# Kernel tuning notes

Measured on AMD Instinct MI355X. Metric: run time of the kernel, lower is better.

The kernel has to match this reference:

```python
"""Two layers of a hybrid diffusion / flow-matching backbone, run for a context pass and a denoising pass that share every weight.

Each layer is ONE adaLN-modulated, RMS-pre-normalised mixer sub-layer with a gated residual add. Four token mixers run in parallel on the same modulated input, and their columns come from a single combined input projection:
  A  short gated convolution (LFM2 style): B * conv3(C * x), centred depthwise width-3.
  B  grouped-query attention (4 q heads, 2 kv heads, head dim 64) with per-head RMS-normalised q/k and 2-D axial rotary positions.
  C  bidirectional multi-scale retention (4 heads, chunkwise-recurrent form, chunk 128). Each direction has its own learned decays and the two directions are summed.
  D  differential attention (4 heads, half-dim 32) with a learned lambda, per-head RMSNorm and a (1 - lambda_init) factor.
Every branch output is multiplied by its own SiLU gate path, projected to D_MODEL, and merged with per-channel sigmoid gates computed from the input. One output projection follows.

Context tokens form an un-noised prefix of the same trunk. They are modulated by c_ctx, read only context tokens, and carry no position. Latent tokens are modulated by c. They attend in one softmax to all context keys plus all latent keys, and their retention scans start from the final context states of the matching direction. The convolution treats context and latent tokens as separate sequences.

Inputs:
  x_prompt (BATCH, SEQ, D_MODEL) context tokens of new requests
  x_sample (DEC_BATCH, DEC_SEQ, D_MODEL) noisy latent tokens, grid row = t // GRID_W, col = t % GRID_W
  cache_gqa_k / cache_gqa_v (DEC_BATCH, DEPTH, PAST_LEN, GQA_KV_HEADS, GQA_HEAD_DIM)
  cache_diff_k (DEC_BATCH, DEPTH, PAST_LEN, DIFF_HEADS, 2, DIFF_HEAD_DIM)
  cache_diff_v (DEC_BATCH, DEPTH, PAST_LEN, DIFF_HEADS, 2*DIFF_HEAD_DIM)
  state_ret (DEC_BATCH, DEPTH, 2[fwd,bwd], RET_HEADS, RET_KEY_DIM, RET_VAL_DIM)
  c (DEC_BATCH, D_MODEL) and c_ctx (D_MODEL,) conditioning, followed by the weights.

Returns the tuple (y_prompt, y_sample, new_cache_gqa_k, new_cache_gqa_v, new_cache_diff_k, new_cache_diff_v, new_state_ret):
  y_prompt (BATCH, SEQ, D_MODEL)
  y_sample (DEC_BATCH, DEC_SEQ, D_MODEL)
  new_cache_gqa_k / new_cache_gqa_v (BATCH, DEPTH, SEQ, GQA_KV_HEADS, GQA_HEAD_DIM)
  new_cache_diff_k (BATCH, DEPTH, SEQ, DIFF_HEADS, 2, DIFF_HEAD_DIM)
  new_cache_diff_v (BATCH, DEPTH, SEQ, DIFF_HEADS, 2*DIFF_HEAD_DIM)
  new_state_ret (BATCH, DEPTH, 2, RET_HEADS, RET_KEY_DIM, RET_VAL_DIM)
"""
import math
import jax, jax.numpy as jnp
from jax import lax
import numpy as np

D_MODEL = 1024
BATCH = 32
SEQ = 256
DEPTH = 2
DEC_BATCH = 8
DEC_SEQ = 4096
PAST_LEN = 512

GRID_W = 64
N_BRANCH = 4
BRANCH_W = 256
CONV_W = 3
GQA_HEADS = 4
GQA_KV_HEADS = 2
GQA_GROUP = GQA_HEADS // GQA_KV_HEADS
GQA_HEAD_DIM = 64
RET_HEADS = 4
RET_KEY_DIM = 64
RET_VAL_DIM = 64
RET_CHUNK = 128
DIFF_HEADS = 4
DIFF_HEAD_DIM = 32
Q_BLOCK = 128
ROPE_THETA = 10000.0
EPS = 1e-6
GQA_Q_W = GQA_HEADS * GQA_HEAD_DIM
GQA_KV_W = GQA_KV_HEADS * GQA_HEAD_DIM
RET_QK_W = RET_HEADS * RET_KEY_DIM
RET_V_W = RET_HEADS * RET_VAL_DIM
DIFF_QK_W = DIFF_HEADS * 2 * DIFF_HEAD_DIM
DIFF_V_W = DIFF_HEADS * 2 * DIFF_HEAD_DIM
IN_WIDTHS = (
    BRANCH_W, BRANCH_W, BRANCH_W, BRANCH_W,
    GQA_Q_W, GQA_KV_W, GQA_KV_W, BRANCH_W,
    RET_QK_W, RET_QK_W, RET_V_W, BRANCH_W,
    DIFF_QK_W, DIFF_QK_W, DIFF_V_W, BRANCH_W,
)
IN_W = sum(IN_WIDTHS)


def split_points():
    return [int(s) for s in np.cumsum(IN_WIDTHS)[:-1]]


def rms_norm(x, gain=None):
    xf = x.astype(jnp.float32)
    y = xf * lax.rsqrt(jnp.mean(xf * xf, axis=-1, keepdims=True) + EPS)
    if gain is not None:
        y = y * gain.astype(jnp.float32)
    return y.astype(x.dtype)


def axial_rope_tables(n_tokens, head_dim):
    rows = n_tokens // GRID_W
    row = jnp.repeat(jnp.arange(rows, dtype=jnp.float32), GRID_W)
    col = jnp.tile(jnp.arange(GRID_W, dtype=jnp.float32), rows)
    n_axis = head_dim // 4
    inv_freq = ROPE_THETA ** (-jnp.arange(n_axis, dtype=jnp.float32) / n_axis)
    ang = jnp.concatenate([row[:, None] * inv_freq, col[:, None] * inv_freq], axis=-1)
    return jnp.cos(ang), jnp.sin(ang)


def apply_rope(x, cos, sin):
    half = x.shape[-1] // 2
    shape = (1, x.shape[1]) + (1,) * (x.ndim - 3) + (half,)
    cos = cos.reshape(shape).astype(x.dtype)
    sin = sin.reshape(shape).astype(x.dtype)
    x1, x2 = x[..., :half], x[..., half:]
    return jnp.concatenate([x1 * cos - x2 * sin, x1 * sin + x2 * cos], axis=-1)


def map_query_blocks(fn, q):
    B, T = q.shape[:2]
    nb = T // Q_BLOCK
    qb = jnp.moveaxis(q.reshape((B, nb, Q_BLOCK) + q.shape[2:]), 1, 0)
    out = lax.map(fn, qb)
    return jnp.moveaxis(out, 0, 1).reshape((B, T) + out.shape[3:])


def gqa_attention(q, k, v):
    scale = GQA_HEAD_DIM ** -0.5

    def block(qb):
        s = jnp.einsum("bqhgd,bshd->bhgqs", qb, k).astype(jnp.float32) * scale
        p = jax.nn.softmax(s, axis=-1).astype(v.dtype)
        return jnp.einsum("bhgqs,bshd->bqhgd", p, v)

    return map_query_blocks(block, q)


def diff_attention(q, k, v, lam):
    scale = DIFF_HEAD_DIM ** -0.5

    def block(qb):
        s = jnp.einsum("bqhcd,bshcd->bhcqs", qb, k).astype(jnp.float32) * scale
        p = jax.nn.softmax(s, axis=-1)
        a = (p[:, :, 0] - lam * p[:, :, 1]).astype(v.dtype)
        return jnp.einsum("bhqs,bshe->bqhe", a, v)

    return map_query_blocks(block, q)


def short_conv_mixer(b_gate, c_gate, u, conv_w):
    g = c_gate * u
    gp = jnp.pad(g, ((0, 0), (1, 1), (0, 0)))
    y = gp[:, :-2] * conv_w[0] + gp[:, 1:-1] * conv_w[1] + gp[:, 2:] * conv_w[2]
    return b_gate * y


def retention_chunkwise(q, k, v, log_gamma, s0):
    """Chunkwise-recurrent retention S_n = gamma S_{n-1} + k_n^T v_n, o_n = q_n S_n.
    q, k: (B, T, H, dk); v: (B, T, H, dv); log_gamma: (H,); s0: (B, H, dk, dv).
    Returns o (B, T, H, dv) float32 and the final state (B, H, dk, dv)."""
    B, T, H, _ = q.shape
    dv = v.shape[-1]
    n_chunks = T // RET_CHUNK
    pos = jnp.arange(RET_CHUNK, dtype=jnp.float32)
    lg = log_gamma.astype(jnp.float32)
    rel = pos[:, None] - pos[None, :]
    decay_mask = jnp.where(rel >= 0, jnp.exp(lg[:, None, None] * jnp.maximum(rel, 0.0)), 0.0)
    q_decay = jnp.exp(lg[None, :] * (pos[:, None] + 1.0))
    k_decay = jnp.exp(lg[None, :] * (RET_CHUNK - 1.0 - pos[:, None]))
    chunk_decay = jnp.exp(lg * RET_CHUNK)

    def to_chunks(a):
        a = a.astype(jnp.float32)
        return jnp.moveaxis(a.reshape(B, n_chunks, RET_CHUNK, H, a.shape[-1]), 1, 0)

    def step(S, blk):
        qc, kc, vc = blk
        scores = jnp.einsum("bihd,bjhd->bhij", qc, kc) * decay_mask
        o = jnp.einsum("bhij,bjhe->bihe", scores, vc)
        o = o + jnp.einsum("bihd,bhde->bihe", qc, S) * q_decay[None, :, :, None]
        S = S * chunk_decay[None, :, None, None] + jnp.einsum(
            "bjhd,bjhe->bhde", kc * k_decay[None, :, :, None], vc)
        return S, o

    s_final, o = lax.scan(step, s0.astype(jnp.float32), (to_chunks(q), to_chunks(k), to_chunks(v)))
    o = jnp.moveaxis(o, 0, 1).reshape(B, T, H, dv)
    return o, s_final


def mixer_sublayer(h, p, lambda_init, rope_gqa, rope_diff, cached):
    """h: (B, T, D) modulated normalised tokens.
    cached=None: context path (tokens read only themselves, no position); returns (out, context tensors).
    cached=(gqa_k, gqa_v, diff_k, diff_v, ret_state): latent path reading the context tensors; returns (out, None)."""
    latent = cached is not None
    B, T, _ = h.shape
    z = h @ p["w_in"]
    (a_bg, a_cg, a_in, a_gate, g_q, g_k, g_v, g_gate,
     r_q, r_k, r_v, r_gate, d_q, d_k, d_v, d_gate) = jnp.split(z, split_points(), axis=-1)

    y_a = short_conv_mixer(a_bg, a_cg, a_in, p["conv_w"])

    gq = rms_norm(g_q.reshape(B, T, GQA_KV_HEADS, GQA_GROUP, GQA_HEAD_DIM), p["gqa_q_gain"])
    gk = rms_norm(g_k.reshape(B, T, GQA_KV_HEADS, GQA_HEAD_DIM), p["gqa_k_gain"])
    gv = g_v.reshape(B, T, GQA_KV_HEADS, GQA_HEAD_DIM)
    if latent:
        gq = apply_rope(gq, *rope_gqa)
        gk_all = jnp.concatenate([cached[0].astype(gk.dtype), apply_rope(gk, *rope_gqa)], axis=1)
        gv_all = jnp.concatenate([cached[1].astype(gv.dtype), gv], axis=1)
    else:
        gk_all, gv_all = gk, gv
    y_b = gqa_attention(gq, gk_all, gv_all).reshape(B, T, GQA_Q_W)

    rq = r_q.reshape(B, T, RET_HEADS, RET_KEY_DIM)
    rk = r_k.reshape(B, T, RET_HEADS, RET_KEY_DIM) * (RET_KEY_DIM ** -0.5)
    rv = r_v.reshape(B, T, RET_HEADS, RET_VAL_DIM)
    log_g = jax.nn.log_sigmoid(p["ret_decay"].astype(jnp.float32))
    if latent:
        s_fwd, s_bwd = cached[4][:, 0], cached[4][:, 1]
    else:
        s_fwd = s_bwd = jnp.zeros((B, RET_HEADS, RET_KEY_DIM, RET_VAL_DIM), jnp.float32)
    o_f, sf_new = retention_chunkwise(rq, rk, rv, log_g[0], s_fwd)
    o_b, sb_new = retention_chunkwise(jnp.flip(rq, 1), jnp.flip(rk, 1), jnp.flip(rv, 1), log_g[1], s_bwd)
    o_r = (o_f + jnp.flip(o_b, 1)).astype(h.dtype)
    y_c = rms_norm(o_r).reshape(B, T, RET_V_W)

    dq = d_q.reshape(B, T, DIFF_HEADS, 2, DIFF_HEAD_DIM)
    dk = d_k.reshape(B, T, DIFF_HEADS, 2, DIFF_HEAD_DIM)
    dv = d_v.reshape(B, T, DIFF_HEADS, 2 * DIFF_HEAD_DIM)
    lam_p = p["diff_lambda"].astype(jnp.float32)
    lam = jnp.exp(jnp.sum(lam_p[0] * lam_p[1])) - jnp.exp(jnp.sum(lam_p[2] * lam_p[3])) + lambda_init
    if latent:
        dq = apply_rope(dq, *rope_diff)
        dk_all = jnp.concatenate([cached[2].astype(dk.dtype), apply_rope(dk, *rope_diff)], axis=1)
        dv_all = jnp.concatenate([cached[3].astype(dv.dtype), dv], axis=1)
    else:
        dk_all, dv_all = dk, dv
    o_d = diff_attention(dq, dk_all, dv_all, lam)
    y_d = (rms_norm(o_d, p["diff_norm_gain"]) * (1.0 - lambda_init)).reshape(B, T, DIFF_V_W)

    branches = (y_a * jax.nn.silu(a_gate), y_b * jax.nn.silu(g_gate),
                y_c * jax.nn.silu(r_gate), y_d * jax.nn.silu(d_gate))
    gates = jax.nn.sigmoid(h @ p["w_mgate"])
    merged = None
    for i, y in enumerate(branches):
        term = gates[..., i * D_MODEL:(i + 1) * D_MODEL] * (y @ p["w_branch"][i])
        merged = term if merged is None else merged + term
    out = merged @ p["w_out"]
    if latent:
        return out, None
    ret_state = jnp.stack([sf_new, sb_new], axis=1).astype(h.dtype)
    return out, (gk, gv, dk, dv, ret_state)


def adaln_params(cond, w_ada_l, b_ada_l):
    mod = jax.nn.silu(cond) @ w_ada_l + b_ada_l
    return jnp.split(mod, 3, axis=-1)


def setup_inputs(seed: int = 0) -> dict:
    key = jax.random.key(seed)
    ks = jax.random.split(key, 24)
    f32 = jnp.float32

    def nrm(k, shape, s):
        return s * jax.random.normal(k, shape, f32)

    ret_logit = jnp.log(2.0 ** (5.0 + jnp.arange(RET_HEADS, dtype=f32)) - 1.0)
    return {
        "x_prompt": nrm(ks[0], (BATCH, SEQ, D_MODEL), 1.0),
        "x_sample": nrm(ks[1], (DEC_BATCH, DEC_SEQ, D_MODEL), 1.0),
        "cache_gqa_k": nrm(ks[2], (DEC_BATCH, DEPTH, PAST_LEN, GQA_KV_HEADS, GQA_HEAD_DIM), 1.0),
        "cache_gqa_v": nrm(ks[3], (DEC_BATCH, DEPTH, PAST_LEN, GQA_KV_HEADS, GQA_HEAD_DIM), 1.0),
        "cache_diff_k": nrm(ks[4], (DEC_BATCH, DEPTH, PAST_LEN, DIFF_HEADS, 2, DIFF_HEAD_DIM), 1.0),
        "cache_diff_v": nrm(ks[5], (DEC_BATCH, DEPTH, PAST_LEN, DIFF_HEADS, 2 * DIFF_HEAD_DIM), 1.0),
        "state_ret": nrm(ks[6], (DEC_BATCH, DEPTH, 2, RET_HEADS, RET_KEY_DIM, RET_VAL_DIM), 0.5),
        "c": nrm(ks[7], (DEC_BATCH, D_MODEL), 1.0),
        "c_ctx": nrm(ks[8], (D_MODEL,), 1.0),
        "w_ada": nrm(ks[9], (DEPTH, D_MODEL, 3 * D_MODEL), 0.3 * D_MODEL ** -0.5),
        "b_ada": nrm(ks[10], (DEPTH, 3 * D_MODEL), 0.01),
        "norm_gain": 1.0 + nrm(ks[11], (DEPTH, D_MODEL), 0.05),
        "w_in": nrm(ks[12], (DEPTH, D_MODEL, IN_W), D_MODEL ** -0.5),
        "conv_w": nrm(ks[13], (DEPTH, CONV_W, BRANCH_W), CONV_W ** -0.5),
        "gqa_q_gain": 1.0 + nrm(ks[14], (DEPTH, GQA_HEAD_DIM), 0.05),
        "gqa_k_gain": 1.0 + nrm(ks[15], (DEPTH, GQA_HEAD_DIM), 0.05),
        "ret_decay": ret_logit + nrm(ks[16], (DEPTH, 2, RET_HEADS), 0.1),
        "diff_lambda": nrm(ks[17], (DEPTH, 4, DIFF_HEAD_DIM), 0.1),
        "diff_norm_gain": 1.0 + nrm(ks[18], (DEPTH, 2 * DIFF_HEAD_DIM), 0.05),
        "w_branch": nrm(ks[19], (DEPTH, N_BRANCH, BRANCH_W, D_MODEL), BRANCH_W ** -0.5),
        "w_mgate": nrm(ks[20], (DEPTH, D_MODEL, N_BRANCH * D_MODEL), D_MODEL ** -0.5),
        "w_out": nrm(ks[21], (DEPTH, D_MODEL, D_MODEL), D_MODEL ** -0.5),
        "final_gain": 1.0 + nrm(ks[22], (D_MODEL,), 0.05),
    }


def reference(x_prompt, x_sample, cache_gqa_k, cache_gqa_v, cache_diff_k, cache_diff_v, state_ret,
              c, c_ctx, w_ada, b_ada, norm_gain, w_in, conv_w, gqa_q_gain, gqa_k_gain, ret_decay,
              diff_lambda, diff_norm_gain, w_branch, w_mgate, w_out, final_gain):
    n_lat = x_sample.shape[1]
    rope_gqa = axial_rope_tables(n_lat, GQA_HEAD_DIM)
    rope_diff = axial_rope_tables(n_lat, DIFF_HEAD_DIM)
    xp, xs = x_prompt, x_sample
    ctx_lists = ([], [], [], [], [])
    for l in range(DEPTH):
        p = dict(w_in=w_in[l], conv_w=conv_w[l], gqa_q_gain=gqa_q_gain[l], gqa_k_gain=gqa_k_gain[l],
                 ret_decay=ret_decay[l], diff_lambda=diff_lambda[l], diff_norm_gain=diff_norm_gain[l],
                 w_branch=w_branch[l], w_mgate=w_mgate[l], w_out=w_out[l])
        lambda_init = 0.8 - 0.6 * math.exp(-0.3 * l)
        shift, scale, gate = adaln_params(c_ctx, w_ada[l], b_ada[l])
        h = rms_norm(xp, norm_gain[l]) * (1.0 + scale) + shift
        out, ctx_tensors = mixer_sublayer(h, p, lambda_init, None, None, None)
        xp = xp + gate * out
        for lst, t in zip(ctx_lists, ctx_tensors):
            lst.append(t)
        shift, scale, gate = adaln_params(c, w_ada[l], b_ada[l])
        h = rms_norm(xs, norm_gain[l]) * (1.0 + scale[:, None]) + shift[:, None]
        cached = (cache_gqa_k[:, l], cache_gqa_v[:, l], cache_diff_k[:, l], cache_diff_v[:, l], state_ret[:, l])
        out, _ = mixer_sublayer(h, p, lambda_init, rope_gqa, rope_diff, cached)
        xs = xs + gate[:, None] * out
    y_prompt = rms_norm(xp, final_gain)
    y_sample = rms_norm(xs, final_gain)
    new_cache_gqa_k = jnp.stack(ctx_lists[0], axis=1)
    new_cache_gqa_v = jnp.stack(ctx_lists[1], axis=1)
    new_cache_diff_k = jnp.stack(ctx_lists[2], axis=1)
    new_cache_diff_v = jnp.stack(ctx_lists[3], axis=1)
    new_state_ret = jnp.stack(ctx_lists[4], axis=1)
    return (y_prompt, y_sample, new_cache_gqa_k, new_cache_gqa_v, new_cache_diff_k, new_cache_diff_v, new_state_ret)
```

## Files before the change

### kernel.hip

```cpp
#include <hip/hip_runtime.h>
#include <hip/hip_bf16.h>
#include <hip/hip_cooperative_groups.h>
#include <cstdio>
namespace cg = cooperative_groups;

typedef unsigned short u16;
using bf16x8 = __attribute__((ext_vector_type(8))) short;
using f32x16 = __attribute__((ext_vector_type(16))) float;
using u32x4 = __attribute__((ext_vector_type(4))) unsigned;
using u32x2 = __attribute__((ext_vector_type(2))) unsigned;

#define DI __device__ __forceinline__
#define MFMA32(a, b, c) __builtin_amdgcn_mfma_f32_32x32x16_bf16((a), (b), (c), 0, 0, 0)

#ifndef REP_A1
#define REP_A1 1
#endif
#ifndef REP_B2
#define REP_B2 1
#endif
#ifndef PIPE_C
#define PIPE_C true
#endif
constexpr int DM = 1024;
constexpr int INW = 3840;
constexpr int MC = 8192;
constexpr int MT = 40960;
constexpr int NKL = 4608;
constexpr int LSTR = 72;
constexpr float EPSN = 1e-6f;
constexpr int SMEM_BYTES = 2 * 2 * 128 * LSTR * 2;

constexpr size_t OUT_GK = 41943040ull;
constexpr size_t OUT_GV = 44040192ull;
constexpr size_t OUT_DK = 46137344ull;
constexpr size_t OUT_DV = 50331648ull;
constexpr size_t OUT_ST = 54525952ull;

struct Params {
  const float *x_prompt, *x_sample, *cache_gk, *cache_gv, *cache_dk, *cache_dv, *state_ret, *c, *c_ctx, *w_ada, *b_ada,
      *norm_gain, *w_in, *conv_w, *q_gain, *k_gain, *ret_decay, *diff_lambda, *diff_gain, *w_branch, *w_mgate, *w_out, *final_gain;
  float* out;
  u16 *WinT, *WgT, *WbT, *WoT;
  float* mod;
  float* rope;
  u16 *H, *Z, *KG, *VtG, *KD, *VtD, *VtGc, *VtDc, *VtRc, *VtRl;
  float* U;
  u16* SinT;
  u16* Y;
  unsigned* bar;
};

typedef float f32x2 __attribute__((ext_vector_type(2)));
typedef __bf16 bf16x2_t __attribute__((ext_vector_type(2)));
DI unsigned pack2(float a, float b) {
  const f32x2 v = {a, b};
  return __builtin_bit_cast(unsigned, __builtin_convertvector(v, bf16x2_t));
}
DI u16 f2bf(float a) { return (u16)(pack2(a, 0.f) & 0xffffu); }
DI float bflo(unsigned v) { return __uint_as_float(v << 16); }
DI float bfhi(unsigned v) { return __uint_as_float(v & 0xffff0000u); }
DI float silu_f(float x) { return x / (1.f + __expf(-x)); }
DI float sigmoid_f(float x) { return 1.f / (1.f + __expf(-x)); }
DI f32x16 zero16() { f32x16 z; _Pragma("unroll") for (int i = 0; i < 16; ++i) z[i] = 0.f; return z; }
DI int otid() { int t = (int)__builtin_amdgcn_workitem_id_x(); asm volatile("" : "+v"(t)); return t; }
DI int vblock() { const int b = (int)blockIdx.x, g = (int)gridDim.x; return ((g & 7) == 0) ? (b & 7) * (g >> 3) + (b >> 3) : b; }
DI size_t tix(int r, int k, int ksl) { return ((size_t)((r >> 7) * ksl + (k >> 5)) << 12) + ((r & 127) << 5) + (k & 31); }
#define XB_TMO      128
#define XB_XCNT(j)  (256  + 64 * (j))
#define XB_XSUB(j)  (1280 + 64 * (j))
#define XB_XGEN(j)  (2304 + 64 * (j))
#define XB_TOP      3328
#define XB_TOPGEN   3392
#define XCD_BAR_WORDS 3456
#define XB_SPIN_CAP (1u << 18)
#define LAS __attribute__((address_space(3)))

__device__ __forceinline__ unsigned xb_ld(unsigned* p)              { return __hip_atomic_load(p, __ATOMIC_RELAXED, __HIP_MEMORY_SCOPE_AGENT); }
__device__ __forceinline__ unsigned xb_add(unsigned* p, unsigned v) { return __hip_atomic_fetch_add(p, v, __ATOMIC_RELAXED, __HIP_MEMORY_SCOPE_AGENT); }
__device__ __forceinline__ unsigned xb_xcc_id() { return (unsigned)__builtin_amdgcn_s_getreg((3 << 11) | 20) & 0xFu; }
#define XB_SPIN(cond, bar) do { unsigned _sp = 0; while (cond) { __builtin_amdgcn_s_sleep(1); \
    if ((++_sp & 255u) == 0u) { if (xb_ld(&(bar)[XB_TMO])) break; if (_sp > XB_SPIN_CAP) { atomicAdd(&(bar)[XB_TMO], 1u); break; } } } } while (0)

struct XcdBarrier {
    unsigned* bar; unsigned x;
    volatile LAS unsigned* st;
};

__device__ __forceinline__ XcdBarrier xcd_barrier_post(unsigned* bar, volatile LAS unsigned* st) {
    XcdBarrier b; b.bar = bar; b.x = xb_xcc_id(); b.st = st;
    if (threadIdx.x == 0) (void)xb_add(&bar[XB_XCNT(b.x)], 1u);
    return b;
}
__device__ __forceinline__ void xcd_barrier_complete(unsigned* bar, unsigned x, unsigned& nloc, unsigned& nx) {
    const unsigned G = gridDim.x * gridDim.y * gridDim.z;
    unsigned sum, cnt, mine, sp = 0u;
    for (;;) {
        sum = 0u; cnt = 0u; mine = 0u;
#pragma unroll
        for (unsigned j = 0; j < 16; ++j) { const unsigned c = xb_ld(&bar[XB_XCNT(j)]); sum += c; cnt += (c > 0u) ? 1u : 0u; mine = (j == x) ? c : mine; }
        if (sum == G) break;
        __builtin_amdgcn_s_sleep(1);
        if ((++sp & 255u) == 0u) { if (xb_ld(&bar[XB_TMO])) break; if (sp > XB_SPIN_CAP) { atomicAdd(&bar[XB_TMO], 1u); break; } }
    }
    nloc = mine > 0u ? mine : 1u; nx = cnt > 0u ? cnt : 1u;
}

__device__ __forceinline__ void xcd_barrier(const XcdBarrier& b) {
    asm volatile("s_waitcnt vmcnt(0)" ::: "memory");
    __syncthreads();
    if (threadIdx.x == 0) {
        unsigned* bar = b.bar;
        __builtin_amdgcn_s_waitcnt(0);
        unsigned nloc = b.st[0], nx = b.st[1];
        if (nloc == 0u) { xcd_barrier_complete(bar, b.x, nloc, nx); b.st[0] = nloc; b.st[1] = nx; }
        const unsigned old = xb_add(&bar[XB_XSUB(b.x)], 1u);
        const unsigned gen = old / nloc;
        if (old + 1u == (gen + 1u) * nloc) {
            __builtin_amdgcn_fence(__ATOMIC_RELEASE, "agent");
            asm volatile("s_waitcnt vmcnt(0)" ::: "memory");
            const unsigned og = xb_add(&bar[XB_TOP], 1u);
            const unsigned tg = og / nx;
            if (og + 1u == (tg + 1u) * nx) xb_add(&bar[XB_TOPGEN], 1u);
            else XB_SPIN(xb_ld(&bar[XB_TOPGEN]) == tg, bar);
            __builtin_amdgcn_fence(__ATOMIC_ACQUIRE, "agent");
            xb_add(&bar[XB_XGEN(b.x)], 1u);
            asm volatile("s_waitcnt vmcnt(0)" ::: "memory");
        } else {
            XB_SPIN(xb_ld(&bar[XB_XGEN(b.x)]) == gen, bar);
            __builtin_amdgcn_fence(__ATOMIC_ACQUIRE, "agent");
            asm volatile("s_waitcnt vmcnt(0)" ::: "memory");
        }
    }
    __syncthreads();
}


DI float wave_sum(float v) {
  _Pragma("unroll") for (int o = 1; o < 64; o <<= 1) v += __shfl_xor(v, o);
  return v;
}

#define VMWAIT(N) asm volatile("s_waitcnt vmcnt(" #N ")" ::: "memory")
#define RAW_BARRIER() do { asm volatile("s_waitcnt lgkmcnt(0)" ::: "memory"); __builtin_amdgcn_s_barrier(); } while (0)
template <int TB>
DI void gemm_acc(const u16* __restrict__ A, const u16* __restrict__ B, int bstride, int nk, f32x16 (&acc)[2][TB], u16* sm) {
  const int tid = otid(), lane = tid & 63, w = tid >> 6, wn = w >> 1, wt = w & 1, l31 = lane & 31, hf = lane >> 5;
  constexpr int NSTG = (TB == 2) ? 4 : 3;
  constexpr int RB = 64 * TB;
  constexpr int STGB = (128 + RB) * 64;
  constexpr int LPB = RB / 64;
  const int lr = tid >> 2, gsl = (tid & 3) ^ ((lr >> 2) & 3);
  const u16* ga = A + lr * 32 + gsl * 8;
  const u16* gb = B + lr * 32 + gsl * 8;
  char* smb = (char*)sm;
  const int wv = __builtin_amdgcn_readfirstlane(w);
  char* smw = smb + wv * 1024;
  const u16* pa[2];
  const u16* pb[LPB];
  _Pragma("unroll") for (int i = 0; i < 2; ++i) pa[i] = ga + 2048 * i;
  _Pragma("unroll") for (int i = 0; i < LPB; ++i) pb[i] = gb + (size_t)(i >> 1) * bstride + 2048 * (i & 1);
#define GEMM_STAGE(ST) do { \
    _Pragma("unroll") for (int i = 0; i < 2; ++i) { \
      __builtin_amdgcn_global_load_lds((const unsigned*)pa[i], (unsigned*)(smw + (ST) * STGB + i * 4096), 16, 0, 0); pa[i] += 4096; } \
    _Pragma("unroll") for (int i = 0; i < LPB; ++i) { \
      __builtin_amdgcn_global_load_lds((const unsigned*)pb[i], (unsigned*)(smw + (ST) * STGB + 8192 + i * 4096), 16, 0, 0); pb[i] += 4096; } \
  } while (0)
  VMWAIT(0);
  _Pragma("unroll") for (int s0 = 0; s0 < NSTG - 1; ++s0) GEMM_STAGE(s0);
  const int sw = (l31 >> 2) & 3;
  const int oa0 = (wn * 64 + l31) * 64 + ((hf ^ sw) << 4), oa1 = (wn * 64 + l31) * 64 + (((2 + hf) ^ sw) << 4);
  const int ob0 = 8192 + (wt * 32 * TB + l31) * 64 + ((hf ^ sw) << 4), ob1 = 8192 + (wt * 32 * TB + l31) * 64 + (((2 + hf) ^ sw) << 4);
  int st = 0, stn = NSTG - 1;
  for (int kt = 0; kt < nk; ++kt) {
    if (kt + NSTG - 2 < nk) { if (TB == 2) VMWAIT(8); else VMWAIT(6); }
    else if (NSTG == 4 && kt + 1 < nk) VMWAIT(4);
    else VMWAIT(0);
    RAW_BARRIER();
    if (kt + NSTG - 1 < nk) GEMM_STAGE(stn);
    __builtin_amdgcn_sched_barrier(0);
    const char* sb = smb + st * STGB;
    bf16x8 fa[2][2], fb[2][TB];
    _Pragma("unroll") for (int a = 0; a < 2; ++a) fa[0][a] = *(const bf16x8*)(sb + oa0 + a * 2048);
    _Pragma("unroll") for (int b = 0; b < TB; ++b) fb[0][b] = *(const bf16x8*)(sb + ob0 + b * 2048);
    _Pragma("unroll") for (int a = 0; a < 2; ++a) fa[1][a] = *(const bf16x8*)(sb + oa1 + a * 2048);
    _Pragma("unroll") for (int b = 0; b < TB; ++b) fb[1][b] = *(const bf16x8*)(sb + ob1 + b * 2048);
    __builtin_amdgcn_sched_barrier(0);
    _Pragma("unroll") for (int ks = 0; ks < 2; ++ks) {
      _Pragma("unroll") for (int a = 0; a < 2; ++a)
        _Pragma("unroll") for (int b = 0; b < TB; ++b) acc[a][b] = MFMA32(fa[ks][a], fb[ks][b], acc[a][b]);
      __builtin_amdgcn_sched_barrier(0);
    }
    st = (st + 1 == NSTG) ? 0 : st + 1;
    stn = (stn + 1 == NSTG) ? 0 : stn + 1;
  }
  RAW_BARRIER();
#undef GEMM_STAGE
}

DI void phase0(const Params& p, unsigned char* smem) {
  const int tid = otid();
  float* tile = (float*)smem;
  for (int job = blockIdx.x; job < 4992; job += gridDim.x) {
    const int l = job / 2496;
    int rem = job - l * 2496;
    const float* src; u16* dst; int C;
    if (rem < 960) { src = p.w_in + (size_t)l * 1024 * 3840; dst = p.WinT + (size_t)l * 3840 * 1024; C = 3840; }
    else if (rem < 1984) { rem -= 960; src = p.w_mgate + (size_t)l * 1024 * 4096; dst = p.WgT + (size_t)l * 4096 * 1024; C = 4096; }
    else if (rem < 2240) { rem -= 1984; src = p.w_branch + (size_t)l * 1024 * 1024; dst = p.WbT + (size_t)l * 1024 * 1024; C = 1024; }
    else { rem -= 2240; src = p.w_out + (size_t)l * 1024 * 1024; dst = p.WoT + (size_t)l * 1024 * 1024; C = 1024; }
    const int tr = rem & 15, tc = rem >> 4;
    const int r0 = tr * 64, c0 = tc * 64;
    __syncthreads();
    _Pragma("unroll") for (int i = 0; i < 4; ++i) {
      const int rr = (tid >> 4) + 16 * i, cc = (tid & 15) * 4;
      const float4 v = *(const float4*)(src + (size_t)(r0 + rr) * C + c0 + cc);
      tile[rr * 65 + cc + 0] = v.x; tile[rr * 65 + cc + 1] = v.y; tile[rr * 65 + cc + 2] = v.z; tile[rr * 65 + cc + 3] = v.w;
    }
    __syncthreads();
    {
      const int n = tid >> 2, kq = (tid & 3) * 16;
      unsigned wv[8];
      _Pragma("unroll") for (int j = 0; j < 8; ++j) wv[j] = pack2(tile[(kq + 2 * j) * 65 + n], tile[(kq + 2 * j + 1) * 65 + n]);
      u16* d = dst + tix(c0 + n, r0 + kq, 32);
      *(uint4*)d = make_uint4(wv[0], wv[1], wv[2], wv[3]);
      *(uint4*)(d + 8) = make_uint4(wv[4], wv[5], wv[6], wv[7]);
    }
  }
  __syncthreads();
  if (blockIdx.x < 384) {
    float* sc = (float*)smem;
    float* red = sc + 9 * 1024;
    for (int i = tid; i < 9 * 1024; i += 256) {
      const int j = i >> 10, k = i & 1023;
      const float cv = (j == 0) ? p.c_ctx[k] : p.c[(j - 1) * 1024 + k];
      sc[i] = silu_f(cv);
    }
    __syncthreads();
    const int item = blockIdx.x, lane = tid & 63, w = tid >> 6;
    const int l = item / 192, n = (item % 192) * 16 + (lane & 15);
    const int kbeg = (w * 4 + (lane >> 4)) * 64;
    float acc[9];
    _Pragma("unroll") for (int j = 0; j < 9; ++j) acc[j] = 0.f;
    const float* wp = p.w_ada + (size_t)l * 1024 * 3072 + n;
    for (int k = kbeg; k < kbeg + 64; k += 8) {
      float wv[8];
      _Pragma("unroll") for (int u = 0; u < 8; ++u) wv[u] = wp[(size_t)(k + u) * 3072];
      _Pragma("unroll") for (int u = 0; u < 8; ++u)
        _Pragma("unroll") for (int j = 0; j < 9; ++j) acc[j] += sc[j * 1024 + k + u] * wv[u];
    }
    _Pragma("unroll") for (int j = 0; j < 9; ++j) {
      acc[j] += __shfl_xor(acc[j], 16);
      acc[j] += __shfl_xor(acc[j], 32);
    }
    if (lane < 16) {
      _Pragma("unroll") for (int j = 0; j < 9; ++j) red[(w * 9 + j) * 16 + lane] = acc[j];
    }
    __syncthreads();
    if (tid < 144) {
      const int j = tid >> 4, nn = tid & 15;
      const int n2 = (item % 192) * 16 + nn;
      const float v = red[(0 * 9 + j) * 16 + nn] + red[(1 * 9 + j) * 16 + nn] + red[(2 * 9 + j) * 16 + nn] + red[(3 * 9 + j) * 16 + nn];
      p.mod[(l * 9 + j) * 3072 + n2] = v + p.b_ada[l * 3072 + n2];
    }
    __syncthreads();
  }
  if (blockIdx.x == gridDim.x - 1) {
    for (int i = tid; i < 1024; i += 256) {
      const int pos = i >> 4, f = i & 15;
      const float inv = powf(10000.f, -(float)f / 16.f);
      const float ang = (float)pos * inv;
      p.rope[2 * i] = cosf(ang);
      p.rope[2 * i + 1] = sinf(ang);
    }
  }
}

DI void phaseA0(const Params& p, int l) {
  const int tid = otid(), lane = tid & 63;
  const int gw = blockIdx.x * 4 + (tid >> 6), nw = gridDim.x * 4;
  const float* ng = p.norm_gain + l * 1024;
  for (int row = gw; row < MT; row += nw) {
    const float* xr = (l == 0) ? (row < MC ? p.x_prompt + (size_t)row * 1024 : p.x_sample + (size_t)(row - MC) * 1024)
                               : p.out + (size_t)row * 1024;
    float4 v[4];
    float ss = 0.f;
    _Pragma("unroll") for (int i = 0; i < 4; ++i) {
      v[i] = ((const float4*)xr)[lane + 64 * i];
      ss += v[i].x * v[i].x + v[i].y * v[i].y + v[i].z * v[i].z + v[i].w * v[i].w;
    }
    ss = wave_sum(ss);
    const float rstd = rsqrtf(ss * (1.f / 1024.f) + EPSN);
    const int j = row < MC ? 0 : 1 + ((row - MC) >> 12);
    const float* shift = p.mod + (l * 9 + j) * 3072;
    const float* scale = shift + 1024;
    _Pragma("unroll") for (int i = 0; i < 4; ++i) {
      const int k = 4 * (lane + 64 * i);
      const float4 g = *(const float4*)(ng + k);
      const float4 s = *(const float4*)(scale + k);
      const float4 sh = *(const float4*)(shift + k);
      const float h0 = v[i].x * rstd * g.x * (1.f + s.x) + sh.x;
      const float h1 = v[i].y * rstd * g.y * (1.f + s.y) + sh.y;
      const float h2 = v[i].z * rstd * g.z * (1.f + s.z) + sh.z;
      const float h3 = v[i].w * rstd * g.w * (1.f + s.w) + sh.w;
      *(uint2*)(p.H + tix(row, k, 32)) = make_uint2(pack2(h0, h1), pack2(h2, h3));
    }
  }
  const int gt = blockIdx.x * 256 + tid, nt = gridDim.x * 256;
  for (int idx = gt; idx < 8 * 65536; idx += nt) {
    const int b = idx >> 16, rem = idx & 65535;
    p.KG[(size_t)b * NKL * 128 + rem] = f2bf(p.cache_gk[(size_t)(b * 2 + l) * 65536 + rem]);
  }
  for (int idx = gt; idx < 8 * 131072; idx += nt) {
    const int b = idx >> 17, rem = idx & 131071;
    p.KD[(size_t)b * NKL * 256 + rem] = f2bf(p.cache_dk[(size_t)(b * 2 + l) * 131072 + rem]);
  }
  for (int idx = gt; idx < 8 * 2 * 64 * 512; idx += nt) {
    const int pk = idx & 511, dv = (idx >> 9) & 63, g = (idx >> 15) & 1, b = idx >> 16;
    p.VtG[((size_t)(b * 2 + g) * 64 + dv) * NKL + pk] = f2bf(p.cache_gv[((size_t)(b * 2 + l) * 512 + pk) * 128 + g * 64 + dv]);
  }
  for (int idx = gt; idx < 8 * 4 * 64 * 512; idx += nt) {
    const int pk = idx & 511, dv = (idx >> 9) & 63, h = (idx >> 15) & 3, b = idx >> 17;
    p.VtD[((size_t)(b * 4 + h) * 64 + dv) * NKL + pk] = f2bf(p.cache_dv[((size_t)(b * 2 + l) * 512 + pk) * 256 + h * 64 + dv]);
  }
}

#define NLOC(a, r) ((a) * 32 + 8 * ((r) >> 2) + 4 * hf + ((r) & 3))

template <int NB>
DI void a1_epilogue(const Params& p, int l, int nbase, int m0w, f32x16 (&acc)[2][NB]) {
  const int lane = otid() & 63, l31 = lane & 31, hf = lane >> 5;
  _Pragma("unroll") for (int b = 0; b < NB; ++b) {
    const int m = m0w + b * 32 + l31;
    const bool ctx = m < MC;
    int bb, t;
    if (ctx) { bb = m >> 8; t = m & 255; } else { const int ml = m - MC; bb = ml >> 12; t = ml & 4095; }
    float v[2][16];
    _Pragma("unroll") for (int a = 0; a < 2; ++a)
      _Pragma("unroll") for (int r = 0; r < 16; ++r) v[a][r] = acc[a][b][r];

    auto rmsn = [&](const float* gain) {
      float ss = 0.f;
      _Pragma("unroll") for (int a = 0; a < 2; ++a)
        _Pragma("unroll") for (int r = 0; r < 16; ++r) ss += v[a][r] * v[a][r];
      ss += __shfl_xor(ss, 32);
      const float rinv = rsqrtf(ss * (1.f / 64.f) + EPSN);
      _Pragma("unroll") for (int a = 0; a < 2; ++a)
        _Pragma("unroll") for (int i = 0; i < 4; ++i) {
          const float4 g = *(const float4*)(gain + a * 32 + 8 * i + 4 * hf);
          v[a][4 * i + 0] *= rinv * g.x; v[a][4 * i + 1] *= rinv * g.y; v[a][4 * i + 2] *= rinv * g.z; v[a][4 * i + 3] *= rinv * g.w;
        }
    };
    auto rope64 = [&]() {
      const int trow = t >> 6, tcol = t & 63;
      const float2* rp = (const float2*)p.rope;
      _Pragma("unroll") for (int r = 0; r < 16; ++r) {
        const int j = 8 * (r >> 2) + 4 * hf + (r & 3);
        const int pos = ((r >> 2) < 2) ? trow : tcol;
        const float2 cs = rp[pos * 16 + (j & 15)];
        const float x1 = v[0][r], x2 = v[1][r];
        v[0][r] = x1 * cs.x - x2 * cs.y;
        v[1][r] = x1 * cs.y + x2 * cs.x;
      }
    };
    auto rope32 = [&]() {
      const int trow = t >> 6, tcol = t & 63;
      const float2* rp = (const float2*)p.rope;
      _Pragma("unroll") for (int a = 0; a < 2; ++a)
        _Pragma("unroll") for (int r = 0; r < 8; ++r) {
          const int j = 8 * (r >> 2) + 4 * hf + (r & 3);
          const int pos = ((r >> 2) == 0) ? trow : tcol;
          const float2 cs = rp[pos * 16 + 2 * (j & 7)];
          const float x1 = v[a][r], x2 = v[a][r + 8];
          v[a][r] = x1 * cs.x - x2 * cs.y;
          v[a][r + 8] = x1 * cs.y + x2 * cs.x;
        }
    };
    auto store_nat = [&](u16* dst) {
      _Pragma("unroll") for (int a = 0; a < 2; ++a)
        _Pragma("unroll") for (int i = 0; i < 4; ++i)
          *(uint2*)(dst + a * 32 + 8 * i + 4 * hf) = make_uint2(pack2(v[a][4 * i], v[a][4 * i + 1]), pack2(v[a][4 * i + 2], v[a][4 * i + 3]));
    };
    auto store_f32 = [&](float* dst) {
      _Pragma("unroll") for (int a = 0; a < 2; ++a)
        _Pragma("unroll") for (int i = 0; i < 4; ++i)
          *(float4*)(dst + a * 32 + 8 * i + 4 * hf) = make_float4(v[a][4 * i], v[a][4 * i + 1], v[a][4 * i + 2], v[a][4 * i + 3]);
    };
    auto store_T = [&](u16* dst, int ld) {
      _Pragma("unroll") for (int a = 0; a < 2; ++a)
        _Pragma("unroll") for (int r = 0; r < 16; ++r) dst[(size_t)NLOC(a, r) * ld] = f2bf(v[a][r]);
    };

    u16* zrow = p.Z + (size_t)m * INW + nbase;
    if (nbase < 1024) {
      store_nat(zrow);
    } else if (nbase < 1280) {
      rmsn(p.q_gain + l * 64);
      if (!ctx) rope64();
      store_nat(zrow);
    } else if (nbase < 1408) {
      const int kvh = (nbase - 1280) >> 6;
      rmsn(p.k_gain + l * 64);
      if (ctx) {
        store_f32(p.out + OUT_GK + ((size_t)(bb * 2 + l) * 256 + t) * 128 + kvh * 64);
        store_nat(zrow);
      } else {
        rope64();
        store_nat(p.KG + ((size_t)bb * NKL + 512 + t) * 128 + kvh * 64);
      }
    } else if (nbase < 1536) {
      const int kvh = (nbase - 1408) >> 6;
      if (ctx) {
        store_f32(p.out + OUT_GV + ((size_t)(bb * 2 + l) * 256 + t) * 128 + kvh * 64);
        store_T(p.VtGc + ((size_t)(bb * 2 + kvh) * 64) * 256 + t, 256);
      } else {
        store_T(p.VtG + ((size_t)(bb * 2 + kvh) * 64) * NKL + 512 + t, NKL);
      }
    } else if (nbase < 2048) {
      store_nat(zrow);
    } else if (nbase < 2304) {
      _Pragma("unroll") for (int a = 0; a < 2; ++a)
        _Pragma("unroll") for (int r = 0; r < 16; ++r) v[a][r] *= 0.125f;
      store_nat(zrow);
    } else if (nbase < 2560) {
      const int hh = (nbase - 2304) >> 6;
      store_nat(zrow);
      if (ctx) store_T(p.VtRc + ((size_t)(bb * 4 + hh) * 64) * 256 + t, 256);
      else store_T(p.VtRl + ((size_t)(bb * 4 + hh) * 64) * 4096 + t, 4096);
    } else if (nbase < 2816) {
      store_nat(zrow);
    } else if (nbase < 3072) {
      if (!ctx) rope32();
      store_nat(zrow);
    } else if (nbase < 3328) {
      const int cb = nbase - 3072;
      if (ctx) {
        store_f32(p.out + OUT_DK + ((size_t)(bb * 2 + l) * 256 + t) * 256 + cb);
        store_nat(zrow);
      } else {
        rope32();
        store_nat(p.KD + ((size_t)bb * NKL + 512 + t) * 256 + cb);
      }
    } else if (nbase < 3584) {
      const int cb = nbase - 3328, hh = cb >> 6;
      if (ctx) {
        store_f32(p.out + OUT_DV + ((size_t)(bb * 2 + l) * 256 + t) * 256 + cb);
        store_T(p.VtDc + ((size_t)(bb * 4 + hh) * 64) * 256 + t, 256);
      } else {
        store_T(p.VtD + ((size_t)(bb * 4 + hh) * 64) * NKL + 512 + t, NKL);
      }
    } else {
      store_nat(zrow);
    }
  }
}

DI void phaseA1(const Params& p, int l, unsigned char* smem) {
  const int w = otid() >> 6, wn = w >> 1, wt = w & 1;
  for (int tile = vblock(); tile < 30 * 160; tile += gridDim.x) {
    const int grp = tile / 800, rem = tile - grp * 800;
    const int tm = rem / 5, tn = grp * 5 + (rem - tm * 5);
    f32x16 acc[2][4];
    _Pragma("unroll") for (int a = 0; a < 2; ++a)
      _Pragma("unroll") for (int b = 0; b < 4; ++b) acc[a][b] = zero16();
    gemm_acc<4>(p.WinT + (size_t)l * 3840 * 1024 + ((size_t)(tn * 32) << 12), p.H + ((size_t)(tm * 2 * 32) << 12), 32 * 4096, 32, acc, (u16*)smem);
    a1_epilogue<4>(p, l, tn * 128 + wn * 64, tm * 256 + wt * 128, acc);
  }
}

DI void ld8(const u16* ptr, float (&f)[8]) {
  const uint4 v = *(const uint4*)ptr;
  f[0] = bflo(v.x); f[1] = bfhi(v.x); f[2] = bflo(v.y); f[3] = bfhi(v.y);
  f[4] = bflo(v.z); f[5] = bfhi(v.z); f[6] = bflo(v.w); f[7] = bfhi(v.w);
}

DI void conv_items(const Params& p, int l) {
  const int gt = blockIdx.x * 256 + otid(), nt = gridDim.x * 256;
  const float* cw = p.conv_w + l * 768;
  for (int idx = gt; idx < MT * 32; idx += nt) {
    const int m = idx >> 5, c8 = (idx & 31) * 8;
    int t, T;
    if (m < MC) { t = m & 255; T = 256; } else { t = (m - MC) & 4095; T = 4096; }
    const u16* zr = p.Z + (size_t)m * INW + c8;
    float bg[8], gt8[8], cgc[8], uc[8], gp[8], gn[8];
    ld8(zr, bg); ld8(zr + 768, gt8); ld8(zr + 256, cgc); ld8(zr + 512, uc);
    if (t > 0) { float a[8], b[8]; ld8(zr - INW + 256, a); ld8(zr - INW + 512, b); _Pragma("unroll") for (int i = 0; i < 8; ++i) gp[i] = a[i] * b[i]; }
    else { _Pragma("unroll") for (int i = 0; i < 8; ++i) gp[i] = 0.f; }
    if (t < T - 1) { float a[8], b[8]; ld8(zr + INW + 256, a); ld8(zr + INW + 512, b); _Pragma("unroll") for (int i = 0; i < 8; ++i) gn[i] = a[i] * b[i]; }
    else { _Pragma("unroll") for (int i = 0; i < 8; ++i) gn[i] = 0.f; }
    float y[8];
    _Pragma("unroll") for (int i = 0; i < 8; ++i) {
      const float w0 = cw[c8 + i], w1 = cw[256 + c8 + i], w2 = cw[512 + c8 + i];
      const float g = cgc[i] * uc[i];
      y[i] = bg[i] * (w0 * gp[i] + w1 * g + w2 * gn[i]) * silu_f(gt8[i]);
    }
    *(uint4*)(p.Y + tix(m, c8, 32)) = make_uint4(pack2(y[0], y[1]), pack2(y[2], y[3]), pack2(y[4], y[5]), pack2(y[6], y[7]));
  }
}

DI float log_gamma(const Params& p, int l, int dir, int h) {
  const float x = p.ret_decay[(l * 2 + dir) * 4 + h];
  return -log1pf(expf(-x));
}

DI void ret_decode(int item, bool& ctx, int& bb, int& h, int& c, int& m0) {
  if (item < 256) { ctx = true; c = item & 1; h = (item >> 1) & 3; bb = item >> 3; m0 = bb * 256 + c * 128; }
  else { const int it = item - 256; ctx = false; c = it & 31; h = (it >> 5) & 3; bb = it >> 7; m0 = MC + bb * 4096 + c * 128; }
}

DI void r1_items(const Params& p, int l, unsigned char* smem) {
  const int tid = otid();
  u16* sK = (u16*)smem;
  u16* sV = sK + 128 * 64;
  float* wf = (float*)(sV + 128 * 64);
  float* wb = wf + 128;
  for (int item = blockIdx.x; item < 1280; item += gridDim.x) {
    bool ctx; int bb, h, c, m0;
    ret_decode(item, ctx, bb, h, c, m0);
    const float lgf = log_gamma(p, l, 0, h), lgb = log_gamma(p, l, 1, h);
    __syncthreads();
    _Pragma("unroll") for (int i = 0; i < 4; ++i) {
      const int cidx = tid + 256 * i, row = cidx >> 3, kc = cidx & 7;
      const u16* zr = p.Z + (size_t)(m0 + row) * INW + h * 64 + kc * 8;
      *(uint4*)(sK + row * 64 + kc * 8) = *(const uint4*)(zr + 2048);
      *(uint4*)(sV + row * 64 + kc * 8) = *(const uint4*)(zr + 2304);
    }
    if (tid < 128) { wf[tid] = expf(lgf * (float)(127 - tid)); wb[tid] = expf(lgb * (float)tid); }
    __syncthreads();
    const int dk0 = (tid >> 4) * 4, dv0 = (tid & 15) * 4;
    float uf[4][4], ub[4][4];
    _Pragma("unroll") for (int i = 0; i < 4; ++i)
      _Pragma("unroll") for (int j = 0; j < 4; ++j) { uf[i][j] = 0.f; ub[i][j] = 0.f; }
    for (int j = 0; j < 128; ++j) {
      const uint2 kv = *(const uint2*)(sK + j * 64 + dk0);
      const uint2 vv = *(const uint2*)(sV + j * 64 + dv0);
      const float k4[4] = {bflo(kv.x), bfhi(kv.x), bflo(kv.y), bfhi(kv.y)};
      const float v4[4] = {bflo(vv.x), bfhi(vv.x), bflo(vv.y), bfhi(vv.y)};
      const float a = wf[j], b = wb[j];
      _Pragma("unroll") for (int i = 0; i < 4; ++i) {
        const float kf = k4[i] * a, kb = k4[i] * b;
        _Pragma("unroll") for (int q = 0; q < 4; ++q) { uf[i][q] += kf * v4[q]; ub[i][q] += kb * v4[q]; }
      }
    }
    float* uo = p.U + (size_t)item * 2 * 4096;
    _Pragma("unroll") for (int i = 0; i < 4; ++i) {
      *(float4*)(uo + (dk0 + i) * 64 + dv0) = make_float4(uf[i][0], uf[i][1], uf[i][2], uf[i][3]);
      *(float4*)(uo + 4096 + (dk0 + i) * 64 + dv0) = make_float4(ub[i][0], ub[i][1], ub[i][2], ub[i][3]);
    }
  }
}

template <bool CTX>
DI void r2_item(const Params& p, int l, int bi) {
  const int tid = otid();
  const int eb = bi & 15, dir = (bi >> 4) & 1, h = (bi >> 5) & 3, bb = bi >> 7;
  const int ep = eb * 256 + tid;
  const int dv = ep >> 6, dk = ep & 63;
  const int e = dk * 64 + dv;
  constexpr int nch = CTX ? 2 : 32;
  const int base = CTX ? (bb * 4 + h) * 2 : 256 + (bb * 4 + h) * 32;
  const float gC = expf(log_gamma(p, l, dir, h) * 128.f);
  float S = CTX ? 0.f : p.state_ret[((((size_t)bb * 2 + l) * 2 + dir) * 4 + h) * 4096 + e];
  float u[nch];
  _Pragma("unroll") for (int i = 0; i < nch; ++i) {
    const int c = dir ? (nch - 1 - i) : i;
    u[i] = p.U[((size_t)(base + c) * 2 + dir) * 4096 + e];
  }
  _Pragma("unroll") for (int i = 0; i < nch; ++i) {
    const int c = dir ? (nch - 1 - i) : i;
    p.SinT[((size_t)(base + c) * 2 + dir) * 4096 + ep] = f2bf(S);
    S = S * gC + u[i];
  }
  if (CTX) p.out[OUT_ST + ((((size_t)bb * 2 + l) * 2 + dir) * 4 + h) * 4096 + e] = S;
}

template <bool DIFF>
DI void attn_item(const Params& p, int l, bool ctx, int bb, int unit, int qb, unsigned char* smem) {
  const int tid = otid(), lane = tid & 63, w = tid >> 6, l31 = lane & 31, hf = lane >> 5;
  const int qi = w & 1, qs = w >> 1;
  const int mq = (ctx ? bb * 256 : MC + bb * 4096) + qb * 64 + qs * 32 + l31;
  const int nkeys = ctx ? 256 : NKL;
  const u16* Kp; const u16* Vt; int ldk, ldv;
  if (!DIFF) {
    if (ctx) { Kp = p.Z + (size_t)(bb * 256) * INW + 1280 + unit * 64; ldk = INW; Vt = p.VtGc + ((size_t)(bb * 2 + unit) * 64) * 256; ldv = 256; }
    else { Kp = p.KG + (size_t)bb * NKL * 128 + unit * 64; ldk = 128; Vt = p.VtG + ((size_t)(bb * 2 + unit) * 64) * NKL; ldv = NKL; }
  } else {
    if (ctx) { Kp = p.Z + (size_t)(bb * 256) * INW + 3072 + unit * 64; ldk = INW; Vt = p.VtDc + ((size_t)(bb * 4 + unit) * 64) * 256; ldv = 256; }
    else { Kp = p.KD + (size_t)bb * NKL * 256 + unit * 64; ldk = 256; Vt = p.VtD + ((size_t)(bb * 4 + unit) * 64) * NKL; ldv = NKL; }
  }
  constexpr int NS = DIFF ? 2 : 4;
  bf16x8 qf[NS];
  {
    const u16* zq = p.Z + (size_t)mq * INW + (DIFF ? 2816 + unit * 64 + qi * 32 : 1024 + (unit * 2 + qi) * 64) + hf * 8;
    _Pragma("unroll") for (int s = 0; s < NS; ++s) qf[s] = *(const bf16x8*)(zq + s * 16);
  }
  const float sc = (DIFF ? 0.17677669529663687f : 0.125f) * 1.4426950408889634f;
  f32x16 O[2];
  O[0] = zero16(); O[1] = zero16();
  float mref = -1e30f, lsum = 0.f;

  char* smb = (char*)smem;
  constexpr int STGB = 16384;
  const int lr = tid >> 3, gch = (tid & 7) ^ ((lr >> 1) & 7);
  const u16* gk = Kp + (size_t)lr * ldk + gch * 8;
  const u16* gv = Vt + (size_t)lr * ldv + gch * 8;
  const int wv = __builtin_amdgcn_readfirstlane(w);
  char* smw = smb + wv * 1024;
  const u16* pk0 = gk; const u16* pk1 = gk + (size_t)32 * ldk;
  const u16* pv0 = gv; const u16* pv1 = gv + (size_t)32 * ldv;
  const size_t kstep = (size_t)64 * ldk;
#define ATT_STAGE(ST) do { \
    __builtin_amdgcn_global_load_lds((const unsigned*)pk0, (unsigned*)(smw + (ST) * STGB), 16, 0, 0); pk0 += kstep; \
    __builtin_amdgcn_global_load_lds((const unsigned*)pk1, (unsigned*)(smw + (ST) * STGB + 4096), 16, 0, 0); pk1 += kstep; \
    __builtin_amdgcn_global_load_lds((const unsigned*)pv0, (unsigned*)(smw + (ST) * STGB + 8192), 16, 0, 0); pv0 += 64; \
    __builtin_amdgcn_global_load_lds((const unsigned*)pv1, (unsigned*)(smw + (ST) * STGB + 8192 + 4096), 16, 0, 0); pv1 += 64; \
  } while (0)
  const int nt = nkeys >> 6;
  __syncthreads();
  VMWAIT(0);
  ATT_STAGE(0); ATT_STAGE(1); ATT_STAGE(2);
  const int sw = (l31 >> 1) & 7;
  const int kq0 = DIFF ? qi * 4 : 0;
  for (int kt = 0; kt < nt; ++kt) {
    if (kt + 2 < nt) VMWAIT(8); else if (kt + 1 < nt) VMWAIT(4); else VMWAIT(0);
    RAW_BARRIER();
    if (kt + 3 < nt) ATT_STAGE((kt + 3) & 3);
    __builtin_amdgcn_sched_barrier(0);
    const char* sK = smb + (kt & 3) * STGB;
    const char* sV = sK + 8192;
    f32x16 S[2];
    _Pragma("unroll") for (int s = 0; s < NS; ++s)
      _Pragma("unroll") for (int k2 = 0; k2 < 2; ++k2) {
        const bf16x8 kf = *(const bf16x8*)(sK + (k2 * 32 + l31) * 128 + (((kq0 + 2 * s + hf) ^ sw) << 4));
        if (s == 0) { const f32x16 zc = {0.f, 0.f, 0.f, 0.f, 0.f, 0.f, 0.f, 0.f, 0.f, 0.f, 0.f, 0.f, 0.f, 0.f, 0.f, 0.f}; S[k2] = MFMA32(kf, qf[s], zc); }
        else S[k2] = MFMA32(kf, qf[s], S[k2]);
      }
    float mx = S[0][0];
    _Pragma("unroll") for (int k2 = 0; k2 < 2; ++k2)
      _Pragma("unroll") for (int r = 0; r < 16; ++r) mx = fmaxf(mx, S[k2][r]);
    mx = fmaxf(mx, __shfl_xor(mx, 32));
    const float mxs = mx * sc;
    if (__builtin_amdgcn_ballot_w64(mxs > mref + 8.f) != 0ull) {
      const float mnew = (mxs > mref + 8.f) ? mxs : mref;
      const float alpha = __builtin_amdgcn_exp2f(mref - mnew);
      mref = mnew;
      lsum *= alpha;
      _Pragma("unroll") for (int a = 0; a < 2; ++a)
        _Pragma("unroll") for (int r = 0; r < 16; ++r) O[a][r] *= alpha;
    }
    const f32x2 sc2 = {sc, sc}, nm2 = {-mref, -mref};
    f32x2 ps2 = {0.f, 0.f};
    bf16x8 pf[4];
    _Pragma("unroll") for (int k2 = 0; k2 < 2; ++k2)
      _Pragma("unroll") for (int u = 0; u < 2; ++u) {
        u32x4 pk;
        _Pragma("unroll") for (int j = 0; j < 4; ++j) {
          f32x2 v = {S[k2][8 * u + 2 * j], S[k2][8 * u + 2 * j + 1]};
          v = v * sc2 + nm2;
          f32x2 e;
          e.x = __builtin_amdgcn_exp2f(v.x);
          e.y = __builtin_amdgcn_exp2f(v.y);
          ps2 += e;
          pk[j] = pack2(e.x, e.y);
        }
        pf[2 * k2 + u] = __builtin_bit_cast(bf16x8, pk);
      }
    lsum += ps2.x + ps2.y;
    _Pragma("unroll") for (int a = 0; a < 2; ++a)
      _Pragma("unroll") for (int s2 = 0; s2 < 4; ++s2) {
        const char* vr = sV + (a * 32 + l31) * 128 + 8 * hf;
        u32x4 vv;
        const u32x2 lo = *(const u32x2*)(vr + (((2 * s2) ^ sw) << 4));
        const u32x2 hi = *(const u32x2*)(vr + (((2 * s2 + 1) ^ sw) << 4));
        vv[0] = lo[0]; vv[1] = lo[1]; vv[2] = hi[0]; vv[3] = hi[1];
        O[a] = MFMA32(__builtin_bit_cast(bf16x8, vv), pf[s2], O[a]);
      }
  }
  RAW_BARRIER();
#undef ATT_STAGE
  const float inv = 1.f / (lsum + __shfl_xor(lsum, 32));
  const u16* zg = p.Z + (size_t)mq * INW;
  if (!DIFF) {
    _Pragma("unroll") for (int a = 0; a < 2; ++a)
      _Pragma("unroll") for (int i = 0; i < 4; ++i) {
        const int col = (unit * 2 + qi) * 64 + a * 32 + 8 * i + 4 * hf;
        const uint2 gv2 = *(const uint2*)(zg + 1536 + col);
        const float y0 = O[a][4 * i + 0] * inv * silu_f(bflo(gv2.x));
        const float y1 = O[a][4 * i + 1] * inv * silu_f(bfhi(gv2.x));
        const float y2 = O[a][4 * i + 2] * inv * silu_f(bflo(gv2.y));
        const float y3 = O[a][4 * i + 3] * inv * silu_f(bfhi(gv2.y));
        *(uint2*)(p.Y + tix(mq, 256 + col, 32)) = make_uint2(pack2(y0, y1), pack2(y2, y3));
      }
  } else {
    float* xb = (float*)smem + qs * 32 * 64;
    if (qi == 1) {
      _Pragma("unroll") for (int a = 0; a < 2; ++a)
        _Pragma("unroll") for (int r = 0; r < 16; ++r) xb[(a * 16 + r) * 64 + lane] = O[a][r] * inv;
    }
    __syncthreads();
    if (qi == 0) {
      const float* lp = p.diff_lambda + l * 128;
      float d1 = 0.f, d2 = 0.f;
      for (int i = 0; i < 32; ++i) { d1 += lp[i] * lp[32 + i]; d2 += lp[64 + i] * lp[96 + i]; }
      const float lam_init = 0.8f - 0.6f * expf(-0.3f * (float)l);
      const float lam = expf(d1) - expf(d2) + lam_init;
      float ss = 0.f;
      _Pragma("unroll") for (int a = 0; a < 2; ++a)
        _Pragma("unroll") for (int r = 0; r < 16; ++r) {
          const float o = O[a][r] * inv - lam * xb[(a * 16 + r) * 64 + lane];
          O[a][r] = o;
          ss += o * o;
        }
      ss += __shfl_xor(ss, 32);
      const float rinv = rsqrtf(ss * (1.f / 64.f) + EPSN) * (1.f - lam_init);
      const float* gn = p.diff_gain + l * 64;
      _Pragma("unroll") for (int a = 0; a < 2; ++a)
        _Pragma("unroll") for (int i = 0; i < 4; ++i) {
          const int nl = a * 32 + 8 * i + 4 * hf;
          const int col = unit * 64 + nl;
          const uint2 gv2 = *(const uint2*)(zg + 3584 + col);
          const float4 g4 = *(const float4*)(gn + nl);
          const float y0 = O[a][4 * i + 0] * rinv * g4.x * silu_f(bflo(gv2.x));
          const float y1 = O[a][4 * i + 1] * rinv * g4.y * silu_f(bfhi(gv2.x));
          const float y2 = O[a][4 * i + 2] * rinv * g4.z * silu_f(bflo(gv2.y));
          const float y3 = O[a][4 * i + 3] * rinv * g4.w * silu_f(bfhi(gv2.y));
          *(uint2*)(p.Y + tix(mq, 768 + col, 32)) = make_uint2(pack2(y0, y1), pack2(y2, y3));
        }
    }
  }
}

DI void r3_item(const Params& p, int l, int item, unsigned char* smem) {
  const int tid = otid(), lane = tid & 63, w = tid >> 6, l31 = lane & 31, hf = lane >> 5;
  bool ctx; int bb, h, c, m0;
  ret_decode(item, ctx, bb, h, c, m0);
  const int iq = w * 32 + l31;
  const int mq = m0 + iq;
  const float LOG2E = 1.4426950408889634f;
  const float lf2 = log_gamma(p, l, 0, h) * LOG2E, lb2 = log_gamma(p, l, 1, h) * LOG2E;
  u16* sK = (u16*)smem;
  u16* sV = sK + 128 * LSTR;
  constexpr int VSTR = 136;
  const u16* Vt = ctx ? p.VtRc + ((size_t)(bb * 4 + h) * 64) * 256 + c * 128 : p.VtRl + ((size_t)(bb * 4 + h) * 64) * 4096 + c * 128;
  const int ldv = ctx ? 256 : 4096;
  __syncthreads();
  _Pragma("unroll") for (int i = 0; i < 4; ++i) {
    const int cidx = tid + 256 * i;
    { const int row = cidx >> 3, kc = cidx & 7;
      *(uint4*)(sK + row * LSTR + kc * 8) = *(const uint4*)(p.Z + (size_t)(m0 + row) * INW + 2048 + h * 64 + kc * 8); }
    { const int dv = cidx >> 4, kc = cidx & 15;
      *(uint4*)(sV + dv * VSTR + kc * 8) = *(const uint4*)(Vt + (size_t)dv * ldv + kc * 8); }
  }
  bf16x8 qf[4];
  {
    const u16* zq = p.Z + (size_t)mq * INW + 1792 + h * 64 + hf * 8;
    _Pragma("unroll") for (int s = 0; s < 4; ++s) qf[s] = *(const bf16x8*)(zq + s * 16);
  }
  __syncthreads();
  f32x16 O[2];
  O[0] = zero16(); O[1] = zero16();
  _Pragma("unroll 1") for (int kt = 0; kt < 2; ++kt) {
    f32x16 S[2];
    S[0] = zero16(); S[1] = zero16();
    _Pragma("unroll") for (int s = 0; s < 4; ++s)
      _Pragma("unroll") for (int k2 = 0; k2 < 2; ++k2) {
        const bf16x8 kf = *(const bf16x8*)(sK + (kt * 64 + k2 * 32 + l31) * LSTR + s * 16 + hf * 8);
        S[k2] = MFMA32(kf, qf[s], S[k2]);
      }
    bf16x8 pf[4];
    _Pragma("unroll") for (int k2 = 0; k2 < 2; ++k2) {
      _Pragma("unroll") for (int r = 0; r < 16; ++r) {
        const int jk = kt * 64 + k2 * 32 + 8 * (r >> 2) + 4 * hf + (r & 3);
        const int d = iq - jk;
        float wgt;
        if (d > 0) wgt = __builtin_amdgcn_exp2f(lf2 * (float)d);
        else if (d < 0) wgt = __builtin_amdgcn_exp2f(lb2 * (float)(-d));
        else wgt = 2.f;
        S[k2][r] *= wgt;
      }
      _Pragma("unroll") for (int u = 0; u < 2; ++u) {
        u32x4 pk;
        pk[0] = pack2(S[k2][8 * u + 0], S[k2][8 * u + 1]);
        pk[1] = pack2(S[k2][8 * u + 2], S[k2][8 * u + 3]);
        pk[2] = pack2(S[k2][8 * u + 4], S[k2][8 * u + 5]);
        pk[3] = pack2(S[k2][8 * u + 6], S[k2][8 * u + 7]);
        pf[2 * k2 + u] = __builtin_bit_cast(bf16x8, pk);
      }
    }
    _Pragma("unroll") for (int a = 0; a < 2; ++a)
      _Pragma("unroll") for (int s2 = 0; s2 < 4; ++s2) {
        const u16* vp = sV + (a * 32 + l31) * VSTR + kt * 64 + 16 * s2 + 4 * hf;
        u32x4 vv;
        const u32x2 lo = *(const u32x2*)vp;
        const u32x2 hi = *(const u32x2*)(vp + 8);
        vv[0] = lo[0]; vv[1] = lo[1]; vv[2] = hi[0]; vv[3] = hi[1];
        O[a] = MFMA32(__builtin_bit_cast(bf16x8, vv), pf[s2], O[a]);
      }
  }
  _Pragma("unroll") for (int dir = 0; dir < 2; ++dir) {
    const u16* st = p.SinT + ((size_t)item * 2 + dir) * 4096;
    const float dq = dir == 0 ? __builtin_amdgcn_exp2f(lf2 * (float)(iq + 1)) : __builtin_amdgcn_exp2f(lb2 * (float)(128 - iq));
    _Pragma("unroll") for (int a = 0; a < 2; ++a) {
      f32x16 X = zero16();
      _Pragma("unroll") for (int s = 0; s < 4; ++s) {
        const bf16x8 sf = *(const bf16x8*)(st + (a * 32 + l31) * 64 + s * 16 + hf * 8);
        X = MFMA32(sf, qf[s], X);
      }
      _Pragma("unroll") for (int r = 0; r < 16; ++r) O[a][r] += X[r] * dq;
    }
  }
  float ss = 0.f;
  _Pragma("unroll") for (int a = 0; a < 2; ++a)
    _Pragma("unroll") for (int r = 0; r < 16; ++r) ss += O[a][r] * O[a][r];
  ss += __shfl_xor(ss, 32);
  const float rinv = rsqrtf(ss * (1.f / 64.f) + EPSN);
  const u16* zg = p.Z + (size_t)mq * INW + 2560 + h * 64;
  _Pragma("unroll") for (int a = 0; a < 2; ++a)
    _Pragma("unroll") for (int i = 0; i < 4; ++i) {
      const int nl = a * 32 + 8 * i + 4 * hf;
      const uint2 gv2 = *(const uint2*)(zg + nl);
      const float y0 = O[a][4 * i + 0] * rinv * silu_f(bflo(gv2.x));
      const float y1 = O[a][4 * i + 1] * rinv * silu_f(bfhi(gv2.x));
      const float y2 = O[a][4 * i + 2] * rinv * silu_f(bflo(gv2.y));
      const float y3 = O[a][4 * i + 3] * rinv * silu_f(bfhi(gv2.y));
      *(uint2*)(p.Y + tix(mq, 512 + h * 64 + nl, 32)) = make_uint2(pack2(y0, y1), pack2(y2, y3));
    }
}

DI void phaseC(const Params& p, int l, unsigned char* smem) {
  const int lane = otid() & 63, w = otid() >> 6, wn = w >> 1, wt = w & 1, l31 = lane & 31, hf = lane >> 5;
  u16* Mg = p.Z;
  for (int tile = vblock(); tile < 8 * 320; tile += gridDim.x) {
    const int grp = tile / 640, rem = tile - grp * 640;
    const int tm = rem >> 1, tn = grp * 2 + (rem & 1);
    unsigned mgp[2][2][8];
    _Pragma("unroll") for (int a = 0; a < 2; ++a)
      _Pragma("unroll") for (int b = 0; b < 2; ++b)
        _Pragma("unroll") for (int r = 0; r < 8; ++r) mgp[a][b][r] = 0u;
    for (int br = 0; br < 4; ++br) {
      unsigned gp[2][2][8];
      {
        f32x16 acc[2][2];
        _Pragma("unroll") for (int a = 0; a < 2; ++a)
          _Pragma("unroll") for (int b = 0; b < 2; ++b) acc[a][b] = zero16();
        gemm_acc<2>(p.WgT + (size_t)l * 4096 * 1024 + ((size_t)((br * 8 + tn) * 32) << 12), p.H + ((size_t)(tm * 32) << 12), 0, 32, acc, (u16*)smem);
        _Pragma("unroll") for (int a = 0; a < 2; ++a)
          _Pragma("unroll") for (int b = 0; b < 2; ++b)
            _Pragma("unroll") for (int r = 0; r < 8; ++r) gp[a][b][r] = pack2(sigmoid_f(acc[a][b][2 * r]), sigmoid_f(acc[a][b][2 * r + 1]));
      }
      f32x16 acc[2][2];
      _Pragma("unroll") for (int a = 0; a < 2; ++a)
        _Pragma("unroll") for (int b = 0; b < 2; ++b) acc[a][b] = zero16();
      gemm_acc<2>(p.WbT + (size_t)l * 1024 * 1024 + ((size_t)(tn * 32 + br * 8) << 12), p.Y + ((size_t)(tm * 32 + br * 8) << 12), 0, 8, acc, (u16*)smem);
      _Pragma("unroll") for (int a = 0; a < 2; ++a)
        _Pragma("unroll") for (int b = 0; b < 2; ++b)
          _Pragma("unroll") for (int r = 0; r < 8; ++r)
            mgp[a][b][r] = pack2(bflo(mgp[a][b][r]) + bflo(gp[a][b][r]) * acc[a][b][2 * r], bfhi(mgp[a][b][r]) + bfhi(gp[a][b][r]) * acc[a][b][2 * r + 1]);
    }
    _Pragma("unroll") for (int b = 0; b < 2; ++b) {
      const int m = tm * 128 + wt * 64 + b * 32 + l31;
      _Pragma("unroll") for (int a = 0; a < 2; ++a)
        _Pragma("unroll") for (int i = 0; i < 4; ++i)
          *(uint2*)(Mg + tix(m, tn * 128 + wn * 64 + a * 32 + 8 * i + 4 * hf, 32)) = make_uint2(mgp[a][b][2 * i], mgp[a][b][2 * i + 1]);
    }
  }
}

DI void phaseD(const Params& p, int l, unsigned char* smem) {
  const int lane = otid() & 63, w = otid() >> 6, wn = w >> 1, wt = w & 1, l31 = lane & 31, hf = lane >> 5;
  const u16* Mg = p.Z;
  for (int tile = vblock(); tile < 8 * 320; tile += gridDim.x) {
    const int tn = tile & 7, tm = tile >> 3;
    f32x16 acc[2][2];
    _Pragma("unroll") for (int a = 0; a < 2; ++a)
      _Pragma("unroll") for (int b = 0; b < 2; ++b) acc[a][b] = zero16();
    gemm_acc<2>(p.WoT + (size_t)l * 1024 * 1024 + ((size_t)(tn * 32) << 12), Mg + ((size_t)(tm * 32) << 12), 0, 32, acc, (u16*)smem);
    _Pragma("unroll") for (int b = 0; b < 2; ++b) {
      const int m = tm * 128 + wt * 64 + b * 32 + l31;
      const int j = m < MC ? 0 : 1 + ((m - MC) >> 12);
      const float* gate = p.mod + (l * 9 + j) * 3072 + 2048 + tn * 128 + wn * 64;
      const float* xr = ((l == 0) ? (m < MC ? p.x_prompt + (size_t)m * 1024 : p.x_sample + (size_t)(m - MC) * 1024) : p.out + (size_t)m * 1024) + tn * 128 + wn * 64;
      float* xo = p.out + (size_t)m * 1024 + tn * 128 + wn * 64;
      _Pragma("unroll") for (int a = 0; a < 2; ++a)
        _Pragma("unroll") for (int i = 0; i < 4; ++i) {
          const int nl = a * 32 + 8 * i + 4 * hf;
          const float4 xv = *(const float4*)(xr + nl);
          const float4 gv = *(const float4*)(gate + nl);
          float4 o;
          o.x = xv.x + gv.x * acc[a][b][4 * i + 0];
          o.y = xv.y + gv.y * acc[a][b][4 * i + 1];
          o.z = xv.z + gv.z * acc[a][b][4 * i + 2];
          o.w = xv.w + gv.w * acc[a][b][4 * i + 3];
          *(float4*)(xo + nl) = o;
        }
    }
  }
}

DI void phaseFinal(const Params& p) {
  const int tid = otid(), lane = tid & 63;
  const int gw = blockIdx.x * 4 + (tid >> 6), nw = gridDim.x * 4;
  for (int row = gw; row < MT; row += nw) {
    float* xr = p.out + (size_t)row * 1024;
    float4 v[4];
    float ss = 0.f;
    _Pragma("unroll") for (int i = 0; i < 4; ++i) {
      v[i] = ((const float4*)xr)[lane + 64 * i];
      ss += v[i].x * v[i].x + v[i].y * v[i].y + v[i].z * v[i].z + v[i].w * v[i].w;
    }
    ss = wave_sum(ss);
    const float rstd = rsqrtf(ss * (1.f / 1024.f) + EPSN);
    _Pragma("unroll") for (int i = 0; i < 4; ++i) {
      const float4 g = *(const float4*)(p.final_gain + 4 * (lane + 64 * i));
      ((float4*)xr)[lane + 64 * i] = make_float4(v[i].x * rstd * g.x, v[i].y * rstd * g.y, v[i].z * rstd * g.z, v[i].w * rstd * g.w);
    }
  }
}

__global__ void __launch_bounds__(256, 2) hybrid_megakernel(Params p) {
  cg::grid_group grid = cg::this_grid();
  __shared__ __attribute__((aligned(16))) unsigned char smem[SMEM_BYTES];
  __shared__ uint4 xb_words;
  if (threadIdx.x == 0) xb_words = make_uint4(0u, 0u, 0u, 0u);
  __syncthreads();
  XcdBarrier xb = xcd_barrier_post(p.bar, (volatile LAS unsigned*)&xb_words);
  phase0(p, smem);
  grid.sync();
  _Pragma("unroll 1") for (int l = 0; l < 2; ++l) {
    phaseA0(p, l);
    xcd_barrier(xb);
    phaseA1(p, l, smem);
    xcd_barrier(xb);
    conv_items(p, l);
    r1_items(p, l, smem);
    xcd_barrier(xb);
    for (int rep = 0; rep < REP_B2; ++rep)
    for (int it = vblock(); it < 1024 + 1024 + 2048 + 256 + 512 + 4096; it += gridDim.x) {
      if (it < 1024) r2_item<false>(p, l, it);
      else if (it < 2048) { const int i = it - 1024; attn_item<false>(p, l, false, i >> 7, (i >> 6) & 1, i & 63, smem); }
      else if (it < 4096) { const int i = it - 2048; attn_item<true>(p, l, false, i >> 8, (i >> 6) & 3, i & 63, smem); }
      else if (it < 4352) { const int i = it - 4096; attn_item<false>(p, l, true, i >> 3, (i >> 2) & 1, i & 3, smem); }
      else if (it < 4864) { const int i = it - 4352; attn_item<true>(p, l, true, i >> 4, (i >> 2) & 3, i & 3, smem); }
      else r2_item<true>(p, l, it - 4864);
    }
    xcd_barrier(xb);
    for (int it = vblock(); it < 1280; it += gridDim.x) r3_item(p, l, it, smem);
    xcd_barrier(xb);
    phaseC(p, l, smem);
    xcd_barrier(xb);
    phaseD(p, l, smem);
    xcd_barrier(xb);
  }
  phaseFinal(p);
}

extern "C" void kernel_launch(void* const* d_in, const int* in_sizes, int n_in, void* d_out, int out_size, void* d_ws, size_t ws_size,
                              hipStream_t stream) {
  static int grid_blocks = 0;
  if (!grid_blocks) {
    int dev = 0, cus = 0, per_cu = 0;
    (void)hipGetDevice(&dev);
    (void)hipDeviceGetAttribute(&cus, hipDeviceAttributeMultiprocessorCount, dev);
    (void)hipOccupancyMaxActiveBlocksPerMultiprocessor(&per_cu, hybrid_megakernel, 256, 0);
    if (per_cu > 2) per_cu = 2;
    if (per_cu < 1) per_cu = 1;
    grid_blocks = cus * per_cu;
  }
  Params p{};
  const float** fin = (const float**)&p.x_prompt;
  for (int i = 0; i < 23; ++i) fin[i] = (const float*)d_in[i];
  p.out = (float*)d_out;
  unsigned char* wsp = (unsigned char*)d_ws;
  size_t off = 0;
  auto take = [&](size_t bytes) { void* r = wsp + off; off += (bytes + 255) & ~(size_t)255; return r; };
  p.WinT = (u16*)take(2ull * 3840 * 1024 * 2);
  p.WgT = (u16*)take(2ull * 4096 * 1024 * 2);
  p.WbT = (u16*)take(2ull * 1024 * 1024 * 2);
  p.WoT = (u16*)take(2ull * 1024 * 1024 * 2);
  p.mod = (float*)take(2ull * 9 * 3072 * 4);
  p.rope = (float*)take(64ull * 16 * 2 * 4);
  p.H = (u16*)take((size_t)MT * 1024 * 2);
  p.Z = (u16*)take((size_t)MT * INW * 2);
  p.KG = (u16*)take(8ull * NKL * 128 * 2);
  p.VtG = (u16*)take(8ull * 2 * 64 * NKL * 2);
  p.KD = (u16*)take(8ull * NKL * 256 * 2);
  p.VtD = (u16*)take(8ull * 4 * 64 * NKL * 2);
  p.VtGc = (u16*)take(32ull * 2 * 64 * 256 * 2);
  p.VtDc = (u16*)take(32ull * 4 * 64 * 256 * 2);
  p.VtRc = (u16*)take(32ull * 4 * 64 * 256 * 2);
  p.VtRl = (u16*)take(8ull * 4 * 64 * 4096 * 2);
  p.U = (float*)take(1280ull * 2 * 4096 * 4);
  p.SinT = (u16*)take(1280ull * 2 * 4096 * 2);
  p.Y = (u16*)take((size_t)MT * 1024 * 2);
  p.bar = (unsigned*)take(XCD_BAR_WORDS * 4);
  if (off > ws_size) { fprintf(stderr, "workspace too small: need %zu have %zu\n", off, ws_size); return; }
  (void)hipMemsetAsync(p.bar, 0, XCD_BAR_WORDS * 4, stream);
  void* args[] = {&p};
  hipError_t e = hipLaunchCooperativeKernel((void*)hybrid_megakernel, dim3(grid_blocks), dim3(256), args, 0, stream);
  if (e != hipSuccess) fprintf(stderr, "cooperative launch failed: %s (grid %d)\n", hipGetErrorString(e), grid_blocks);
}
```

Baseline: 5.380 ms.

## Use fixed workspace offsets, kernarg params, staged epilogue stores and permuted V layout

The per-buffer workspace pointers become compile-time offsets from a single workspace base, and kernel parameters are read straight from the kernarg segment, which lowers scalar register pressure and avoids copying the parameter struct. The A1 epilogue now stages natural-layout rows through LDS so global stores are coalesced. Transposed V buffers are written with a key permutation, and the gemm gains a BMAP variant that changes the B-operand mapping and loads fragments per k-step. The phase-C store pattern also changes and mod computation now loops over items. These independent changes touch many phases at once, and the permuted layout has to match whatever reads it.

New measurement: 5.022 ms. 6.7% less time.

```diff
diff --git a/kernel.hip b/kernel.hip
--- a/kernel.hip
+++ b/kernel.hip
@@ -37,22 +37,38 @@
 constexpr size_t OUT_DV = 50331648ull;
 constexpr size_t OUT_ST = 54525952ull;
 
+constexpr size_t OFF_WinT = 0ull;
+constexpr size_t OFF_WgT = 15728640ull;
+constexpr size_t OFF_WbT = 32505856ull;
+constexpr size_t OFF_WoT = 36700160ull;
+constexpr size_t OFF_mod = 40894464ull;
+constexpr size_t OFF_rope = 41115648ull;
+constexpr size_t OFF_H = 41123840ull;
+constexpr size_t OFF_Z = 125009920ull;
+constexpr size_t OFF_KG = 439582720ull;
+constexpr size_t OFF_VtG = 449019904ull;
+constexpr size_t OFF_KD = 458457088ull;
+constexpr size_t OFF_VtD = 477331456ull;
+constexpr size_t OFF_VtGc = 496205824ull;
+constexpr size_t OFF_VtDc = 498302976ull;
+constexpr size_t OFF_VtRc = 502497280ull;
+constexpr size_t OFF_VtRl = 506691584ull;
+constexpr size_t OFF_U = 523468800ull;
+constexpr size_t OFF_SinT = 565411840ull;
+constexpr size_t OFF_Y = 586383360ull;
+constexpr size_t OFF_bar = 670269440ull;
+constexpr size_t WS_NEED = 670283264ull;
 struct Params {
   const float *x_prompt, *x_sample, *cache_gk, *cache_gv, *cache_dk, *cache_dv, *state_ret, *c, *c_ctx, *w_ada, *b_ada,
       *norm_gain, *w_in, *conv_w, *q_gain, *k_gain, *ret_decay, *diff_lambda, *diff_gain, *w_branch, *w_mgate, *w_out, *final_gain;
   float* out;
-  u16 *WinT, *WgT, *WbT, *WoT;
-  float* mod;
-  float* rope;
-  u16 *H, *Z, *KG, *VtG, *KD, *VtD, *VtGc, *VtDc, *VtRc, *VtRl;
-  float* U;
-  u16* SinT;
-  u16* Y;
-  unsigned* bar;
+  unsigned char* ws;
 };
 
 typedef float f32x2 __attribute__((ext_vector_type(2)));
 typedef __bf16 bf16x2_t __attribute__((ext_vector_type(2)));
+typedef const Params __attribute__((address_space(4))) CPar;
+DI CPar& PP() { CPar* q = (CPar*)__builtin_amdgcn_kernarg_segment_ptr(); asm volatile("" : "+s"(q)); return *q; }
 DI unsigned pack2(float a, float b) {
   const f32x2 v = {a, b};
   return __builtin_bit_cast(unsigned, __builtin_convertvector(v, bf16x2_t));
@@ -136,6 +152,7 @@
 }
 
 
+DI int kperm(int t) { return (t & ~12) | ((t & 4) << 1) | ((t & 8) >> 1); }
 DI float wave_sum(float v) {
   _Pragma("unroll") for (int o = 1; o < 64; o <<= 1) v += __shfl_xor(v, o);
   return v;
@@ -143,7 +160,7 @@
 
 #define VMWAIT(N) asm volatile("s_waitcnt vmcnt(" #N ")" ::: "memory")
 #define RAW_BARRIER() do { asm volatile("s_waitcnt lgkmcnt(0)" ::: "memory"); __builtin_amdgcn_s_barrier(); } while (0)
-template <int TB>
+template <int TB, bool BMAP = false>
 DI void gemm_acc(const u16* __restrict__ A, const u16* __restrict__ B, int bstride, int nk, f32x16 (&acc)[2][TB], u16* sm) {
   const int tid = otid(), lane = tid & 63, w = tid >> 6, wn = w >> 1, wt = w & 1, l31 = lane & 31, hf = lane >> 5;
   constexpr int NSTG = (TB == 2) ? 4 : 3;
@@ -159,7 +176,7 @@
   const u16* pa[2];
   const u16* pb[LPB];
   _Pragma("unroll") for (int i = 0; i < 2; ++i) pa[i] = ga + 2048 * i;
-  _Pragma("unroll") for (int i = 0; i < LPB; ++i) pb[i] = gb + (size_t)(i >> 1) * bstride + 2048 * (i & 1);
+  _Pragma("unroll") for (int i = 0; i < LPB; ++i) pb[i] = BMAP ? gb + (size_t)(i & 1) * bstride + 2048 * (i >> 1) : gb + (size_t)(i >> 1) * bstride + 2048 * (i & 1);
 #define GEMM_STAGE(ST) do { \
     _Pragma("unroll") for (int i = 0; i < 2; ++i) { \
       __builtin_amdgcn_global_load_lds((const unsigned*)pa[i], (unsigned*)(smw + (ST) * STGB + i * 4096), 16, 0, 0); pa[i] += 4096; } \
@@ -180,16 +197,28 @@
     if (kt + NSTG - 1 < nk) GEMM_STAGE(stn);
     __builtin_amdgcn_sched_barrier(0);
     const char* sb = smb + st * STGB;
-    bf16x8 fa[2][2], fb[2][TB];
-    _Pragma("unroll") for (int a = 0; a < 2; ++a) fa[0][a] = *(const bf16x8*)(sb + oa0 + a * 2048);
-    _Pragma("unroll") for (int b = 0; b < TB; ++b) fb[0][b] = *(const bf16x8*)(sb + ob0 + b * 2048);
-    _Pragma("unroll") for (int a = 0; a < 2; ++a) fa[1][a] = *(const bf16x8*)(sb + oa1 + a * 2048);
-    _Pragma("unroll") for (int b = 0; b < TB; ++b) fb[1][b] = *(const bf16x8*)(sb + ob1 + b * 2048);
-    __builtin_amdgcn_sched_barrier(0);
-    _Pragma("unroll") for (int ks = 0; ks < 2; ++ks) {
-      _Pragma("unroll") for (int a = 0; a < 2; ++a)
-        _Pragma("unroll") for (int b = 0; b < TB; ++b) acc[a][b] = MFMA32(fa[ks][a], fb[ks][b], acc[a][b]);
+    if (!BMAP) {
+      bf16x8 fa[2][2], fb[2][TB];
+      _Pragma("unroll") for (int a = 0; a < 2; ++a) fa[0][a] = *(const bf16x8*)(sb + oa0 + a * 2048);
+      _Pragma("unroll") for (int b = 0; b < TB; ++b) fb[0][b] = *(const bf16x8*)(sb + ob0 + b * 2048);
+      _Pragma("unroll") for (int a = 0; a < 2; ++a) fa[1][a] = *(const bf16x8*)(sb + oa1 + a * 2048);
+      _Pragma("unroll") for (int b = 0; b < TB; ++b) fb[1][b] = *(const bf16x8*)(sb + ob1 + b * 2048);
       __builtin_amdgcn_sched_barrier(0);
+      _Pragma("unroll") for (int ks = 0; ks < 2; ++ks) {
+        _Pragma("unroll") for (int a = 0; a < 2; ++a)
+          _Pragma("unroll") for (int b = 0; b < TB; ++b) acc[a][b] = MFMA32(fa[ks][a], fb[ks][b], acc[a][b]);
+        __builtin_amdgcn_sched_barrier(0);
+      }
+    } else {
+      _Pragma("unroll") for (int ks = 0; ks < 2; ++ks) {
+        bf16x8 fa[2], fb[TB];
+        _Pragma("unroll") for (int a = 0; a < 2; ++a) fa[a] = *(const bf16x8*)(sb + (ks ? oa1 : oa0) + a * 2048);
+        _Pragma("unroll") for (int b = 0; b < TB; ++b) fb[b] = *(const bf16x8*)(sb + (ks ? ob1 : ob0) + b * 2048);
+        __builtin_amdgcn_sched_barrier(0);
+        _Pragma("unroll") for (int a = 0; a < 2; ++a)
+          _Pragma("unroll") for (int b = 0; b < TB; ++b) acc[a][b] = MFMA32(fa[a], fb[b], acc[a][b]);
+        __builtin_amdgcn_sched_barrier(0);
+      }
     }
     st = (st + 1 == NSTG) ? 0 : st + 1;
     stn = (stn + 1 == NSTG) ? 0 : stn + 1;
@@ -198,17 +227,17 @@
 #undef GEMM_STAGE
 }
 
-DI void phase0(const Params& p, unsigned char* smem) {
+DI void phase0(CPar& p, unsigned char* smem) {
   const int tid = otid();
   float* tile = (float*)smem;
   for (int job = blockIdx.x; job < 4992; job += gridDim.x) {
     const int l = job / 2496;
     int rem = job - l * 2496;
     const float* src; u16* dst; int C;
-    if (rem < 960) { src = p.w_in + (size_t)l * 1024 * 3840; dst = p.WinT + (size_t)l * 3840 * 1024; C = 3840; }
-    else if (rem < 1984) { rem -= 960; src = p.w_mgate + (size_t)l * 1024 * 4096; dst = p.WgT + (size_t)l * 4096 * 1024; C = 4096; }
-    else if (rem < 2240) { rem -= 1984; src = p.w_branch + (size_t)l * 1024 * 1024; dst = p.WbT + (size_t)l * 1024 * 1024; C = 1024; }
-    else { rem -= 2240; src = p.w_out + (size_t)l * 1024 * 1024; dst = p.WoT + (size_t)l * 1024 * 1024; C = 1024; }
+    if (rem < 960) { src = p.w_in + (size_t)l * 1024 * 3840; dst = ((u16*)(p.ws + OFF_WinT)) + (size_t)l * 3840 * 1024; C = 3840; }
+    else if (rem < 1984) { rem -= 960; src = p.w_mgate + (size_t)l * 1024 * 4096; dst = ((u16*)(p.ws + OFF_WgT)) + (size_t)l * 4096 * 1024; C = 4096; }
+    else if (rem < 2240) { rem -= 1984; src = p.w_branch + (size_t)l * 1024 * 1024; dst = ((u16*)(p.ws + OFF_WbT)) + (size_t)l * 1024 * 1024; C = 1024; }
+    else { rem -= 2240; src = p.w_out + (size_t)l * 1024 * 1024; dst = ((u16*)(p.ws + OFF_WoT)) + (size_t)l * 1024 * 1024; C = 1024; }
     const int tr = rem & 15, tc = rem >> 4;
     const int r0 = tr * 64, c0 = tc * 64;
     __syncthreads();
@@ -229,6 +258,7 @@
   }
   __syncthreads();
   if (blockIdx.x < 384) {
+  {
     float* sc = (float*)smem;
     float* red = sc + 9 * 1024;
     for (int i = tid; i < 9 * 1024; i += 256) {
@@ -237,7 +267,8 @@
       sc[i] = silu_f(cv);
     }
     __syncthreads();
-    const int item = blockIdx.x, lane = tid & 63, w = tid >> 6;
+    for (int item = blockIdx.x; item < 384; item += gridDim.x) {
+    const int lane = tid & 63, w = tid >> 6;
     const int l = item / 192, n = (item % 192) * 16 + (lane & 15);
     const int kbeg = (w * 4 + (lane >> 4)) * 64;
     float acc[9];
@@ -261,22 +292,24 @@
       const int j = tid >> 4, nn = tid & 15;
       const int n2 = (item % 192) * 16 + nn;
       const float v = red[(0 * 9 + j) * 16 + nn] + red[(1 * 9 + j) * 16 + nn] + red[(2 * 9 + j) * 16 + nn] + red[(3 * 9 + j) * 16 + nn];
-      p.mod[(l * 9 + j) * 3072 + n2] = v + p.b_ada[l * 3072 + n2];
+      ((float*)(p.ws + OFF_mod))[(l * 9 + j) * 3072 + n2] = v + p.b_ada[l * 3072 + n2];
     }
     __syncthreads();
+    }
+  }
   }
   if (blockIdx.x == gridDim.x - 1) {
     for (int i = tid; i < 1024; i += 256) {
       const int pos = i >> 4, f = i & 15;
       const float inv = powf(10000.f, -(float)f / 16.f);
       const float ang = (float)pos * inv;
-      p.rope[2 * i] = cosf(ang);
-      p.rope[2 * i + 1] = sinf(ang);
-    }
-  }
-}
-
-DI void phaseA0(const Params& p, int l) {
+      ((float*)(p.ws + OFF_rope))[2 * i] = cosf(ang);
+      ((float*)(p.ws + OFF_rope))[2 * i + 1] = sinf(ang);
+    }
+  }
+}
+
+DI void phaseA0(CPar& p, int l) {
   const int tid = otid(), lane = tid & 63;
   const int gw = blockIdx.x * 4 + (tid >> 6), nw = gridDim.x * 4;
   const float* ng = p.norm_gain + l * 1024;
@@ -292,7 +325,7 @@
     ss = wave_sum(ss);
     const float rstd = rsqrtf(ss * (1.f / 1024.f) + EPSN);
     const int j = row < MC ? 0 : 1 + ((row - MC) >> 12);
-    const float* shift = p.mod + (l * 9 + j) * 3072;
+    const float* shift = ((float*)(p.ws + OFF_mod)) + (l * 9 + j) * 3072;
     const float* scale = shift + 1024;
     _Pragma("unroll") for (int i = 0; i < 4; ++i) {
       const int k = 4 * (lane + 64 * i);
@@ -303,33 +336,34 @@
       const float h1 = v[i].y * rstd * g.y * (1.f + s.y) + sh.y;
       const float h2 = v[i].z * rstd * g.z * (1.f + s.z) + sh.z;
       const float h3 = v[i].w * rstd * g.w * (1.f + s.w) + sh.w;
-      *(uint2*)(p.H + tix(row, k, 32)) = make_uint2(pack2(h0, h1), pack2(h2, h3));
+      *(uint2*)(((u16*)(p.ws + OFF_H)) + tix(row, k, 32)) = make_uint2(pack2(h0, h1), pack2(h2, h3));
     }
   }
   const int gt = blockIdx.x * 256 + tid, nt = gridDim.x * 256;
   for (int idx = gt; idx < 8 * 65536; idx += nt) {
     const int b = idx >> 16, rem = idx & 65535;
-    p.KG[(size_t)b * NKL * 128 + rem] = f2bf(p.cache_gk[(size_t)(b * 2 + l) * 65536 + rem]);
+    ((u16*)(p.ws + OFF_KG))[(size_t)b * NKL * 128 + rem] = f2bf(p.cache_gk[(size_t)(b * 2 + l) * 65536 + rem]);
   }
   for (int idx = gt; idx < 8 * 131072; idx += nt) {
     const int b = idx >> 17, rem = idx & 131071;
-    p.KD[(size_t)b * NKL * 256 + rem] = f2bf(p.cache_dk[(size_t)(b * 2 + l) * 131072 + rem]);
+    ((u16*)(p.ws + OFF_KD))[(size_t)b * NKL * 256 + rem] = f2bf(p.cache_dk[(size_t)(b * 2 + l) * 131072 + rem]);
   }
   for (int idx = gt; idx < 8 * 2 * 64 * 512; idx += nt) {
     const int pk = idx & 511, dv = (idx >> 9) & 63, g = (idx >> 15) & 1, b = idx >> 16;
-    p.VtG[((size_t)(b * 2 + g) * 64 + dv) * NKL + pk] = f2bf(p.cache_gv[((size_t)(b * 2 + l) * 512 + pk) * 128 + g * 64 + dv]);
+    ((u16*)(p.ws + OFF_VtG))[((size_t)(b * 2 + g) * 64 + dv) * NKL + kperm(pk)] = f2bf(p.cache_gv[((size_t)(b * 2 + l) * 512 + pk) * 128 + g * 64 + dv]);
   }
   for (int idx = gt; idx < 8 * 4 * 64 * 512; idx += nt) {
     const int pk = idx & 511, dv = (idx >> 9) & 63, h = (idx >> 15) & 3, b = idx >> 17;
-    p.VtD[((size_t)(b * 4 + h) * 64 + dv) * NKL + pk] = f2bf(p.cache_dv[((size_t)(b * 2 + l) * 512 + pk) * 256 + h * 64 + dv]);
+    ((u16*)(p.ws + OFF_VtD))[((size_t)(b * 4 + h) * 64 + dv) * NKL + kperm(pk)] = f2bf(p.cache_dv[((size_t)(b * 2 + l) * 512 + pk) * 256 + h * 64 + dv]);
   }
 }
 
 #define NLOC(a, r) ((a) * 32 + 8 * ((r) >> 2) + 4 * hf + ((r) & 3))
 
 template <int NB>
-DI void a1_epilogue(const Params& p, int l, int nbase, int m0w, f32x16 (&acc)[2][NB]) {
+DI void a1_epilogue(CPar& p, int l, int nbase, int m0w, f32x16 (&acc)[2][NB], unsigned char* smem) {
   const int lane = otid() & 63, l31 = lane & 31, hf = lane >> 5;
+  u16* stg = (u16*)smem + (otid() >> 6) * (32 * 68);
   _Pragma("unroll") for (int b = 0; b < NB; ++b) {
     const int m = m0w + b * 32 + l31;
     const bool ctx = m < MC;
@@ -353,7 +387,7 @@
     };
     auto rope64 = [&]() {
       const int trow = t >> 6, tcol = t & 63;
-      const float2* rp = (const float2*)p.rope;
+      const float2* rp = (const float2*)((float*)(p.ws + OFF_rope));
       _Pragma("unroll") for (int r = 0; r < 16; ++r) {
         const int j = 8 * (r >> 2) + 4 * hf + (r & 3);
         const int pos = ((r >> 2) < 2) ? trow : tcol;
@@ -365,7 +399,7 @@
     };
     auto rope32 = [&]() {
       const int trow = t >> 6, tcol = t & 63;
-      const float2* rp = (const float2*)p.rope;
+      const float2* rp = (const float2*)((float*)(p.ws + OFF_rope));
       _Pragma("unroll") for (int a = 0; a < 2; ++a)
         _Pragma("unroll") for (int r = 0; r < 8; ++r) {
           const int j = 8 * (r >> 2) + 4 * hf + (r & 3);
@@ -379,7 +413,15 @@
     auto store_nat = [&](u16* dst) {
       _Pragma("unroll") for (int a = 0; a < 2; ++a)
         _Pragma("unroll") for (int i = 0; i < 4; ++i)
-          *(uint2*)(dst + a * 32 + 8 * i + 4 * hf) = make_uint2(pack2(v[a][4 * i], v[a][4 * i + 1]), pack2(v[a][4 * i + 2], v[a][4 * i + 3]));
+          *(uint2*)(stg + l31 * 68 + a * 32 + 8 * i + 4 * hf) = make_uint2(pack2(v[a][4 * i], v[a][4 * i + 1]), pack2(v[a][4 * i + 2], v[a][4 * i + 3]));
+      const unsigned long long dp = (unsigned long long)dst;
+      _Pragma("unroll") for (int j = 0; j < 8; ++j) {
+        const int row = (lane >> 4) + 4 * j;
+        const unsigned lo = __shfl((unsigned)dp, row), hi = __shfl((unsigned)(dp >> 32), row);
+        u16* rp = (u16*)(((unsigned long long)hi << 32) | lo);
+        const uint2 val = *(const uint2*)(stg + row * 68 + (lane & 15) * 4);
+        *(uint2*)(rp + (lane & 15) * 4) = val;
+      }
     };
     auto store_f32 = [&](float* dst) {
       _Pragma("unroll") for (int a = 0; a < 2; ++a)
@@ -391,7 +433,7 @@
         _Pragma("unroll") for (int r = 0; r < 16; ++r) dst[(size_t)NLOC(a, r) * ld] = f2bf(v[a][r]);
     };
 
-    u16* zrow = p.Z + (size_t)m * INW + nbase;
+    u16* zrow = ((u16*)(p.ws + OFF_Z)) + (size_t)m * INW + nbase;
     if (nbase < 1024) {
       store_nat(zrow);
     } else if (nbase < 1280) {
@@ -406,15 +448,15 @@
         store_nat(zrow);
       } else {
         rope64();
-        store_nat(p.KG + ((size_t)bb * NKL + 512 + t) * 128 + kvh * 64);
+        store_nat(((u16*)(p.ws + OFF_KG)) + ((size_t)bb * NKL + 512 + t) * 128 + kvh * 64);
       }
     } else if (nbase < 1536) {
       const int kvh = (nbase - 1408) >> 6;
       if (ctx) {
         store_f32(p.out + OUT_GV + ((size_t)(bb * 2 + l) * 256 + t) * 128 + kvh * 64);
-        store_T(p.VtGc + ((size_t)(bb * 2 + kvh) * 64) * 256 + t, 256);
+        store_T(((u16*)(p.ws + OFF_VtGc)) + ((size_t)(bb * 2 + kvh) * 64) * 256 + kperm(t), 256);
       } else {
-        store_T(p.VtG + ((size_t)(bb * 2 + kvh) * 64) * NKL + 512 + t, NKL);
+        store_T(((u16*)(p.ws + OFF_VtG)) + ((size_t)(bb * 2 + kvh) * 64) * NKL + 512 + kperm(t), NKL);
       }
     } else if (nbase < 2048) {
       store_nat(zrow);
@@ -425,8 +467,8 @@
     } else if (nbase < 2560) {
       const int hh = (nbase - 2304) >> 6;
       store_nat(zrow);
-      if (ctx) store_T(p.VtRc + ((size_t)(bb * 4 + hh) * 64) * 256 + t, 256);
-      else store_T(p.VtRl + ((size_t)(bb * 4 + hh) * 64) * 4096 + t, 4096);
+      if (ctx) store_T(((u16*)(p.ws + OFF_VtRc)) + ((size_t)(bb * 4 + hh) * 64) * 256 + kperm(t), 256);
+      else store_T(((u16*)(p.ws + OFF_VtRl)) + ((size_t)(bb * 4 + hh) * 64) * 4096 + kperm(t), 4096);
     } else if (nbase < 2816) {
       store_nat(zrow);
     } else if (nbase < 3072) {
@@ -439,15 +481,15 @@
         store_nat(zrow);
       } else {
         rope32();
-        store_nat(p.KD + ((size_t)bb * NKL + 512 + t) * 256 + cb);
+        store_nat(((u16*)(p.ws + OFF_KD)) + ((size_t)bb * NKL + 512 + t) * 256 + cb);
       }
     } else if (nbase < 3584) {
       const int cb = nbase - 3328, hh = cb >> 6;
       if (ctx) {
         store_f32(p.out + OUT_DV + ((size_t)(bb * 2 + l) * 256 + t) * 256 + cb);
-        store_T(p.VtDc + ((size_t)(bb * 4 + hh) * 64) * 256 + t, 256);
+        store_T(((u16*)(p.ws + OFF_VtDc)) + ((size_t)(bb * 4 + hh) * 64) * 256 + kperm(t), 256);
       } else {
-        store_T(p.VtD + ((size_t)(bb * 4 + hh) * 64) * NKL + 512 + t, NKL);
+        store_T(((u16*)(p.ws + OFF_VtD)) + ((size_t)(bb * 4 + hh) * 64) * NKL + 512 + kperm(t), NKL);
       }
     } else {
       store_nat(zrow);
@@ -455,7 +497,7 @@
   }
 }
 
-DI void phaseA1(const Params& p, int l, unsigned char* smem) {
+DI void phaseA1(CPar& p, int l, unsigned char* smem) {
   const int w = otid() >> 6, wn = w >> 1, wt = w & 1;
   for (int tile = vblock(); tile < 30 * 160; tile += gridDim.x) {
     const int grp = tile / 800, rem = tile - grp * 800;
@@ -463,8 +505,9 @@
     f32x16 acc[2][4];
     _Pragma("unroll") for (int a = 0; a < 2; ++a)
       _Pragma("unroll") for (int b = 0; b < 4; ++b) acc[a][b] = zero16();
-    gemm_acc<4>(p.WinT + (size_t)l * 3840 * 1024 + ((size_t)(tn * 32) << 12), p.H + ((size_t)(tm * 2 * 32) << 12), 32 * 4096, 32, acc, (u16*)smem);
-    a1_epilogue<4>(p, l, tn * 128 + wn * 64, tm * 256 + wt * 128, acc);
+    gemm_acc<4>(((u16*)(p.ws + OFF_WinT)) + (size_t)l * 3840 * 1024 + ((size_t)(tn * 32) << 12), ((u16*)(p.ws + OFF_H)) + ((size_t)(tm * 2 * 32) << 12), 32 * 4096, 32, acc, (u16*)smem);
+    a1_epilogue<4>(p, l, tn * 128 + wn * 64, tm * 256 + wt * 128, acc, smem);
+    __syncthreads();
   }
 }
 
@@ -474,14 +517,14 @@
   f[4] = bflo(v.z); f[5] = bfhi(v.z); f[6] = bflo(v.w); f[7] = bfhi(v.w);
 }
 
-DI void conv_items(const Params& p, int l) {
+DI void conv_items(CPar& p, int l) {
   const int gt = blockIdx.x * 256 + otid(), nt = gridDim.x * 256;
   const float* cw = p.conv_w + l * 768;
   for (int idx = gt; idx < MT * 32; idx += nt) {
     const int m = idx >> 5, c8 = (idx & 31) * 8;
     int t, T;
     if (m < MC) { t = m & 255; T = 256; } else { t = (m - MC) & 4095; T = 4096; }
-    const u16* zr = p.Z + (size_t)m * INW + c8;
+    const u16* zr = ((u16*)(p.ws + OFF_Z)) + (size_t)m * INW + c8;
     float bg[8], gt8[8], cgc[8], uc[8], gp[8], gn[8];
     ld8(zr, bg); ld8(zr + 768, gt8); ld8(zr + 256, cgc); ld8(zr + 512, uc);
     if (t > 0) { float a[8], b[8]; ld8(zr - INW + 256, a); ld8(zr - INW + 512, b); _Pragma("unroll") for (int i = 0; i < 8; ++i) gp[i] = a[i] * b[i]; }
@@ -494,11 +537,11 @@
       const float g = cgc[i] * uc[i];
       y[i] = bg[i] * (w0 * gp[i] + w1 * g + w2 * gn[i]) * silu_f(gt8[i]);
     }
-    *(uint4*)(p.Y + tix(m, c8, 32)) = make_uint4(pack2(y[0], y[1]), pack2(y[2], y[3]), pack2(y[4], y[5]), pack2(y[6], y[7]));
-  }
-}
-
-DI float log_gamma(const Params& p, int l, int dir, int h) {
+    *(uint4*)(((u16*)(p.ws + OFF_Y)) + tix(m, c8, 32)) = make_uint4(pack2(y[0], y[1]), pack2(y[2], y[3]), pack2(y[4], y[5]), pack2(y[6], y[7]));
+  }
+}
+
+DI float log_gamma(CPar& p, int l, int dir, int h) {
   const float x = p.ret_decay[(l * 2 + dir) * 4 + h];
   return -log1pf(expf(-x));
 }
@@ -508,7 +551,7 @@
   else { const int it = item - 256; ctx = false; c = it & 31; h = (it >> 5) & 3; bb = it >> 7; m0 = MC + bb * 4096 + c * 128; }
 }
 
-DI void r1_items(const Params& p, int l, unsigned char* smem) {
+DI void r1_items(CPar& p, int l, unsigned char* smem) {
   const int tid = otid();
   u16* sK = (u16*)smem;
   u16* sV = sK + 128 * 64;
@@ -521,7 +564,7 @@
     __syncthreads();
     _Pragma("unroll") for (int i = 0; i < 4; ++i) {
       const int cidx = tid + 256 * i, row = cidx >> 3, kc = cidx & 7;
-      const u16* zr = p.Z + (size_t)(m0 + row) * INW + h * 64 + kc * 8;
+      const u16* zr = ((u16*)(p.ws + OFF_Z)) + (size_t)(m0 + row) * INW + h * 64 + kc * 8;
       *(uint4*)(sK + row * 64 + kc * 8) = *(const uint4*)(zr + 2048);
       *(uint4*)(sV + row * 64 + kc * 8) = *(const uint4*)(zr + 2304);
     }
@@ -542,7 +585,7 @@
         _Pragma("unroll") for (int q = 0; q < 4; ++q) { uf[i][q] += kf * v4[q]; ub[i][q] += kb * v4[q]; }
       }
     }
-    float* uo = p.U + (size_t)item * 2 * 4096;
+    float* uo = ((float*)(p.ws + OFF_U)) + (size_t)item * 2 * 4096;
     _Pragma("unroll") for (int i = 0; i < 4; ++i) {
       *(float4*)(uo + (dk0 + i) * 64 + dv0) = make_float4(uf[i][0], uf[i][1], uf[i][2], uf[i][3]);
       *(float4*)(uo + 4096 + (dk0 + i) * 64 + dv0) = make_float4(ub[i][0], ub[i][1], ub[i][2], ub[i][3]);
@@ -551,7 +594,7 @@
 }
 
 template <bool CTX>
-DI void r2_item(const Params& p, int l, int bi) {
+DI void r2_item(CPar& p, int l, int bi) {
   const int tid = otid();
   const int eb = bi & 15, dir = (bi >> 4) & 1, h = (bi >> 5) & 3, bb = bi >> 7;
   const int ep = eb * 256 + tid;
@@ -564,34 +607,34 @@
   float u[nch];
   _Pragma("unroll") for (int i = 0; i < nch; ++i) {
     const int c = dir ? (nch - 1 - i) : i;
-    u[i] = p.U[((size_t)(base + c) * 2 + dir) * 4096 + e];
+    u[i] = ((float*)(p.ws + OFF_U))[((size_t)(base + c) * 2 + dir) * 4096 + e];
   }
   _Pragma("unroll") for (int i = 0; i < nch; ++i) {
     const int c = dir ? (nch - 1 - i) : i;
-    p.SinT[((size_t)(base + c) * 2 + dir) * 4096 + ep] = f2bf(S);
+    ((u16*)(p.ws + OFF_SinT))[((size_t)(base + c) * 2 + dir) * 4096 + ep] = f2bf(S);
     S = S * gC + u[i];
   }
   if (CTX) p.out[OUT_ST + ((((size_t)bb * 2 + l) * 2 + dir) * 4 + h) * 4096 + e] = S;
 }
 
 template <bool DIFF>
-DI void attn_item(const Params& p, int l, bool ctx, int bb, int unit, int qb, unsigned char* smem) {
+DI void attn_item(CPar& p, int l, bool ctx, int bb, int unit, int qb, unsigned char* smem) {
   const int tid = otid(), lane = tid & 63, w = tid >> 6, l31 = lane & 31, hf = lane >> 5;
   const int qi = w & 1, qs = w >> 1;
   const int mq = (ctx ? bb * 256 : MC + bb * 4096) + qb * 64 + qs * 32 + l31;
   const int nkeys = ctx ? 256 : NKL;
   const u16* Kp; const u16* Vt; int ldk, ldv;
   if (!DIFF) {
-    if (ctx) { Kp = p.Z + (size_t)(bb * 256) * INW + 1280 + unit * 64; ldk = INW; Vt = p.VtGc + ((size_t)(bb * 2 + unit) * 64) * 256; ldv = 256; }
-    else { Kp = p.KG + (size_t)bb * NKL * 128 + unit * 64; ldk = 128; Vt = p.VtG + ((size_t)(bb * 2 + unit) * 64) * NKL; ldv = NKL; }
+    if (ctx) { Kp = ((u16*)(p.ws + OFF_Z)) + (size_t)(bb * 256) * INW + 1280 + unit * 64; ldk = INW; Vt = ((u16*)(p.ws + OFF_VtGc)) + ((size_t)(bb * 2 + unit) * 64) * 256; ldv = 256; }
+    else { Kp = ((u16*)(p.ws + OFF_KG)) + (size_t)bb * NKL * 128 + unit * 64; ldk = 128; Vt = ((u16*)(p.ws + OFF_VtG)) + ((size_t)(bb * 2 + unit) * 64) * NKL; ldv = NKL; }
   } else {
-    if (ctx) { Kp = p.Z + (size_t)(bb * 256) * INW + 3072 + unit * 64; ldk = INW; Vt = p.VtDc + ((size_t)(bb * 4 + unit) * 64) * 256; ldv = 256; }
-    else { Kp = p.KD + (size_t)bb * NKL * 256 + unit * 64; ldk = 256; Vt = p.VtD + ((size_t)(bb * 4 + unit) * 64) * NKL; ldv = NKL; }
+    if (ctx) { Kp = ((u16*)(p.ws + OFF_Z)) + (size_t)(bb * 256) * INW + 3072 + unit * 64; ldk = INW; Vt = ((u16*)(p.ws + OFF_VtDc)) + ((size_t)(bb * 4 + unit) * 64) * 256; ldv = 256; }
+    else { Kp = ((u16*)(p.ws + OFF_KD)) + (size_t)bb * NKL * 256 + unit * 64; ldk = 256; Vt = ((u16*)(p.ws + OFF_VtD)) + ((size_t)(bb * 4 + unit) * 64) * NKL; ldv = NKL; }
   }
   constexpr int NS = DIFF ? 2 : 4;
   bf16x8 qf[NS];
   {
-    const u16* zq = p.Z + (size_t)mq * INW + (DIFF ? 2816 + unit * 64 + qi * 32 : 1024 + (unit * 2 + qi) * 64) + hf * 8;
+    const u16* zq = ((u16*)(p.ws + OFF_Z)) + (size_t)mq * INW + (DIFF ? 2816 + unit * 64 + qi * 32 : 1024 + (unit * 2 + qi) * 64) + hf * 8;
     _Pragma("unroll") for (int s = 0; s < NS; ++s) qf[s] = *(const bf16x8*)(zq + s * 16);
   }
   const float sc = (DIFF ? 0.17677669529663687f : 0.125f) * 1.4426950408889634f;
@@ -668,18 +711,14 @@
     lsum += ps2.x + ps2.y;
     _Pragma("unroll") for (int a = 0; a < 2; ++a)
       _Pragma("unroll") for (int s2 = 0; s2 < 4; ++s2) {
-        const char* vr = sV + (a * 32 + l31) * 128 + 8 * hf;
-        u32x4 vv;
-        const u32x2 lo = *(const u32x2*)(vr + (((2 * s2) ^ sw) << 4));
-        const u32x2 hi = *(const u32x2*)(vr + (((2 * s2 + 1) ^ sw) << 4));
-        vv[0] = lo[0]; vv[1] = lo[1]; vv[2] = hi[0]; vv[3] = hi[1];
-        O[a] = MFMA32(__builtin_bit_cast(bf16x8, vv), pf[s2], O[a]);
+        const bf16x8 vf = *(const bf16x8*)(sV + (a * 32 + l31) * 128 + (((2 * s2 + hf) ^ sw) << 4));
+        O[a] = MFMA32(vf, pf[s2], O[a]);
       }
   }
   RAW_BARRIER();
 #undef ATT_STAGE
   const float inv = 1.f / (lsum + __shfl_xor(lsum, 32));
-  const u16* zg = p.Z + (size_t)mq * INW;
+  const u16* zg = ((u16*)(p.ws + OFF_Z)) + (size_t)mq * INW;
   if (!DIFF) {
     _Pragma("unroll") for (int a = 0; a < 2; ++a)
       _Pragma("unroll") for (int i = 0; i < 4; ++i) {
@@ -689,7 +728,7 @@
         const float y1 = O[a][4 * i + 1] * inv * silu_f(bfhi(gv2.x));
         const float y2 = O[a][4 * i + 2] * inv * silu_f(bflo(gv2.y));
         const float y3 = O[a][4 * i + 3] * inv * silu_f(bfhi(gv2.y));
-        *(uint2*)(p.Y + tix(mq, 256 + col, 32)) = make_uint2(pack2(y0, y1), pack2(y2, y3));
+        *(uint2*)(((u16*)(p.ws + OFF_Y)) + tix(mq, 256 + col, 32)) = make_uint2(pack2(y0, y1), pack2(y2, y3));
       }
   } else {
     float* xb = (float*)smem + qs * 32 * 64;
@@ -724,13 +763,13 @@
           const float y1 = O[a][4 * i + 1] * rinv * g4.y * silu_f(bfhi(gv2.x));
           const float y2 = O[a][4 * i + 2] * rinv * g4.z * silu_f(bflo(gv2.y));
           const float y3 = O[a][4 * i + 3] * rinv * g4.w * silu_f(bfhi(gv2.y));
-          *(uint2*)(p.Y + tix(mq, 768 + col, 32)) = make_uint2(pack2(y0, y1), pack2(y2, y3));
+          *(uint2*)(((u16*)(p.ws + OFF_Y)) + tix(mq, 768 + col, 32)) = make_uint2(pack2(y0, y1), pack2(y2, y3));
         }
     }
   }
 }
 
-DI void r3_item(const Params& p, int l, int item, unsigned char* smem) {
+DI void r3_item(CPar& p, int l, int item, unsigned char* smem) {
   const int tid = otid(), lane = tid & 63, w = tid >> 6, l31 = lane & 31, hf = lane >> 5;
   bool ctx; int bb, h, c, m0;
   ret_decode(item, ctx, bb, h, c, m0);
@@ -741,19 +780,19 @@
   u16* sK = (u16*)smem;
   u16* sV = sK + 128 * LSTR;
   constexpr int VSTR = 136;
-  const u16* Vt = ctx ? p.VtRc + ((size_t)(bb * 4 + h) * 64) * 256 + c * 128 : p.VtRl + ((size_t)(bb * 4 + h) * 64) * 4096 + c * 128;
+  const u16* Vt = ctx ? ((u16*)(p.ws + OFF_VtRc)) + ((size_t)(bb * 4 + h) * 64) * 256 + c * 128 : ((u16*)(p.ws + OFF_VtRl)) + ((size_t)(bb * 4 + h) * 64) * 4096 + c * 128;
   const int ldv = ctx ? 256 : 4096;
   __syncthreads();
   _Pragma("unroll") for (int i = 0; i < 4; ++i) {
     const int cidx = tid + 256 * i;
     { const int row = cidx >> 3, kc = cidx & 7;
-      *(uint4*)(sK + row * LSTR + kc * 8) = *(const uint4*)(p.Z + (size_t)(m0 + row) * INW + 2048 + h * 64 + kc * 8); }
+      *(uint4*)(sK + row * LSTR + kc * 8) = *(const uint4*)(((u16*)(p.ws + OFF_Z)) + (size_t)(m0 + row) * INW + 2048 + h * 64 + kc * 8); }
     { const int dv = cidx >> 4, kc = cidx & 15;
       *(uint4*)(sV + dv * VSTR + kc * 8) = *(const uint4*)(Vt + (size_t)dv * ldv + kc * 8); }
   }
   bf16x8 qf[4];
   {
-    const u16* zq = p.Z + (size_t)mq * INW + 1792 + h * 64 + hf * 8;
+    const u16* zq = ((u16*)(p.ws + OFF_Z)) + (size_t)mq * INW + 1792 + h * 64 + hf * 8;
     _Pragma("unroll") for (int s = 0; s < 4; ++s) qf[s] = *(const bf16x8*)(zq + s * 16);
   }
   __syncthreads();
@@ -789,16 +828,12 @@
     }
     _Pragma("unroll") for (int a = 0; a < 2; ++a)
       _Pragma("unroll") for (int s2 = 0; s2 < 4; ++s2) {
-        const u16* vp = sV + (a * 32 + l31) * VSTR + kt * 64 + 16 * s2 + 4 * hf;
-        u32x4 vv;
-        const u32x2 lo = *(const u32x2*)vp;
-        const u32x2 hi = *(const u32x2*)(vp + 8);
-        vv[0] = lo[0]; vv[1] = lo[1]; vv[2] = hi[0]; vv[3] = hi[1];
-        O[a] = MFMA32(__builtin_bit_cast(bf16x8, vv), pf[s2], O[a]);
+        const bf16x8 vf = *(const bf16x8*)(sV + (a * 32 + l31) * VSTR + kt * 64 + 16 * s2 + 8 * hf);
+        O[a] = MFMA32(vf, pf[s2], O[a]);
       }
   }
   _Pragma("unroll") for (int dir = 0; dir < 2; ++dir) {
-    const u16* st = p.SinT + ((size_t)item * 2 + dir) * 4096;
+    const u16* st = ((u16*)(p.ws + OFF_SinT)) + ((size_t)item * 2 + dir) * 4096;
     const float dq = dir == 0 ? __builtin_amdgcn_exp2f(lf2 * (float)(iq + 1)) : __builtin_amdgcn_exp2f(lb2 * (float)(128 - iq));
     _Pragma("unroll") for (int a = 0; a < 2; ++a) {
       f32x16 X = zero16();
@@ -814,7 +849,7 @@
     _Pragma("unroll") for (int r = 0; r < 16; ++r) ss += O[a][r] * O[a][r];
   ss += __shfl_xor(ss, 32);
   const float rinv = rsqrtf(ss * (1.f / 64.f) + EPSN);
-  const u16* zg = p.Z + (size_t)mq * INW + 2560 + h * 64;
+  const u16* zg = ((u16*)(p.ws + OFF_Z)) + (size_t)mq * INW + 2560 + h * 64;
   _Pragma("unroll") for (int a = 0; a < 2; ++a)
     _Pragma("unroll") for (int i = 0; i < 4; ++i) {
       const int nl = a * 32 + 8 * i + 4 * hf;
@@ -823,13 +858,13 @@
       const float y1 = O[a][4 * i + 1] * rinv * silu_f(bfhi(gv2.x));
       const float y2 = O[a][4 * i + 2] * rinv * silu_f(bflo(gv2.y));
       const float y3 = O[a][4 * i + 3] * rinv * silu_f(bfhi(gv2.y));
-      *(uint2*)(p.Y + tix(mq, 512 + h * 64 + nl, 32)) = make_uint2(pack2(y0, y1), pack2(y2, y3));
-    }
-}
-
-DI void phaseC(const Params& p, int l, unsigned char* smem) {
+      *(uint2*)(((u16*)(p.ws + OFF_Y)) + tix(mq, 512 + h * 64 + nl, 32)) = make_uint2(pack2(y0, y1), pack2(y2, y3));
+    }
+}
+
+DI void phaseC(CPar& p, int l, unsigned char* smem) {
   const int lane = otid() & 63, w = otid() >> 6, wn = w >> 1, wt = w & 1, l31 = lane & 31, hf = lane >> 5;
-  u16* Mg = p.Z;
+  u16* Mg = ((u16*)(p.ws + OFF_Z));
   for (int tile = vblock(); tile < 8 * 320; tile += gridDim.x) {
     const int grp = tile / 640, rem = tile - grp * 640;
     const int tm = rem >> 1, tn = grp * 2 + (rem & 1);
@@ -837,48 +872,55 @@
     _Pragma("unroll") for (int a = 0; a < 2; ++a)
       _Pragma("unroll") for (int b = 0; b < 2; ++b)
         _Pragma("unroll") for (int r = 0; r < 8; ++r) mgp[a][b][r] = 0u;
-    for (int br = 0; br < 4; ++br) {
-      unsigned gp[2][2][8];
+    const u16* Ht = ((u16*)(p.ws + OFF_H)) + ((size_t)(tm * 32) << 12);
+    _Pragma("unroll 1") for (int pr = 0; pr < 2; ++pr) {
+      unsigned gp[2][4][8];
       {
+        f32x16 acc[2][4];
+        _Pragma("unroll") for (int a = 0; a < 2; ++a)
+          _Pragma("unroll") for (int b = 0; b < 4; ++b) acc[a][b] = zero16();
+        gemm_acc<4, true>(Ht, ((u16*)(p.ws + OFF_WgT)) + (size_t)l * 4096 * 1024 + ((size_t)((pr * 16 + tn) * 32) << 12), 8 * 32 * 4096, 32, acc, (u16*)smem);
+        _Pragma("unroll") for (int a = 0; a < 2; ++a)
+          _Pragma("unroll") for (int b = 0; b < 4; ++b)
+            _Pragma("unroll") for (int r = 0; r < 8; ++r) gp[a][b][r] = pack2(sigmoid_f(acc[a][b][2 * r]), sigmoid_f(acc[a][b][2 * r + 1]));
+      }
+      _Pragma("unroll") for (int bh = 0; bh < 2; ++bh) {
+        const int br = pr * 2 + bh;
         f32x16 acc[2][2];
         _Pragma("unroll") for (int a = 0; a < 2; ++a)
           _Pragma("unroll") for (int b = 0; b < 2; ++b) acc[a][b] = zero16();
-        gemm_acc<2>(p.WgT + (size_t)l * 4096 * 1024 + ((size_t)((br * 8 + tn) * 32) << 12), p.H + ((size_t)(tm * 32) << 12), 0, 32, acc, (u16*)smem);
+        gemm_acc<2>(((u16*)(p.ws + OFF_Y)) + ((size_t)(tm * 32 + br * 8) << 12), ((u16*)(p.ws + OFF_WbT)) + (size_t)l * 1024 * 1024 + ((size_t)(tn * 32 + br * 8) << 12), 0, 8, acc, (u16*)smem);
         _Pragma("unroll") for (int a = 0; a < 2; ++a)
           _Pragma("unroll") for (int b = 0; b < 2; ++b)
-            _Pragma("unroll") for (int r = 0; r < 8; ++r) gp[a][b][r] = pack2(sigmoid_f(acc[a][b][2 * r]), sigmoid_f(acc[a][b][2 * r + 1]));
-      }
-      f32x16 acc[2][2];
-      _Pragma("unroll") for (int a = 0; a < 2; ++a)
-        _Pragma("unroll") for (int b = 0; b < 2; ++b) acc[a][b] = zero16();
-      gemm_acc<2>(p.WbT + (size_t)l * 1024 * 1024 + ((size_t)(tn * 32 + br * 8) << 12), p.Y + ((size_t)(tm * 32 + br * 8) << 12), 0, 8, acc, (u16*)smem);
-      _Pragma("unroll") for (int a = 0; a < 2; ++a)
-        _Pragma("unroll") for (int b = 0; b < 2; ++b)
-          _Pragma("unroll") for (int r = 0; r < 8; ++r)
-            mgp[a][b][r] = pack2(bflo(mgp[a][b][r]) + bflo(gp[a][b][r]) * acc[a][b][2 * r], bfhi(mgp[a][b][r]) + bfhi(gp[a][b][r]) * acc[a][b][2 * r + 1]);
-    }
-    _Pragma("unroll") for (int b = 0; b < 2; ++b) {
-      const int m = tm * 128 + wt * 64 + b * 32 + l31;
-      _Pragma("unroll") for (int a = 0; a < 2; ++a)
-        _Pragma("unroll") for (int i = 0; i < 4; ++i)
-          *(uint2*)(Mg + tix(m, tn * 128 + wn * 64 + a * 32 + 8 * i + 4 * hf, 32)) = make_uint2(mgp[a][b][2 * i], mgp[a][b][2 * i + 1]);
-    }
-  }
-}
-
-DI void phaseD(const Params& p, int l, unsigned char* smem) {
+            _Pragma("unroll") for (int r = 0; r < 8; ++r)
+              mgp[a][b][r] = pack2(bflo(mgp[a][b][r]) + bflo(gp[a][bh * 2 + b][r]) * acc[a][b][2 * r], bfhi(mgp[a][b][r]) + bfhi(gp[a][bh * 2 + b][r]) * acc[a][b][2 * r + 1]);
+      }
+    }
+    _Pragma("unroll") for (int a = 0; a < 2; ++a)
+      _Pragma("unroll") for (int b = 0; b < 2; ++b) {
+        const int n = tn * 128 + wt * 64 + b * 32 + l31;
+        _Pragma("unroll") for (int r = 0; r < 8; ++r) {
+          const int t0 = tm * 128 + wn * 64 + a * 32 + 8 * ((2 * r) >> 2) + 4 * hf + ((2 * r) & 3);
+          Mg[tix(t0, n, 32)] = (u16)(mgp[a][b][r] & 0xffffu);
+          Mg[tix(t0 + 1, n, 32)] = (u16)(mgp[a][b][r] >> 16);
+        }
+      }
+  }
+}
+
+DI void phaseD(CPar& p, int l, unsigned char* smem) {
   const int lane = otid() & 63, w = otid() >> 6, wn = w >> 1, wt = w & 1, l31 = lane & 31, hf = lane >> 5;
-  const u16* Mg = p.Z;
+  const u16* Mg = ((u16*)(p.ws + OFF_Z));
   for (int tile = vblock(); tile < 8 * 320; tile += gridDim.x) {
     const int tn = tile & 7, tm = tile >> 3;
     f32x16 acc[2][2];
     _Pragma("unroll") for (int a = 0; a < 2; ++a)
       _Pragma("unroll") for (int b = 0; b < 2; ++b) acc[a][b] = zero16();
-    gemm_acc<2>(p.WoT + (size_t)l * 1024 * 1024 + ((size_t)(tn * 32) << 12), Mg + ((size_t)(tm * 32) << 12), 0, 32, acc, (u16*)smem);
+    gemm_acc<2>(((u16*)(p.ws + OFF_WoT)) + (size_t)l * 1024 * 1024 + ((size_t)(tn * 32) << 12), Mg + ((size_t)(tm * 32) << 12), 0, 32, acc, (u16*)smem);
     _Pragma("unroll") for (int b = 0; b < 2; ++b) {
       const int m = tm * 128 + wt * 64 + b * 32 + l31;
       const int j = m < MC ? 0 : 1 + ((m - MC) >> 12);
-      const float* gate = p.mod + (l * 9 + j) * 3072 + 2048 + tn * 128 + wn * 64;
+      const float* gate = ((float*)(p.ws + OFF_mod)) + (l * 9 + j) * 3072 + 2048 + tn * 128 + wn * 64;
       const float* xr = ((l == 0) ? (m < MC ? p.x_prompt + (size_t)m * 1024 : p.x_sample + (size_t)(m - MC) * 1024) : p.out + (size_t)m * 1024) + tn * 128 + wn * 64;
       float* xo = p.out + (size_t)m * 1024 + tn * 128 + wn * 64;
       _Pragma("unroll") for (int a = 0; a < 2; ++a)
@@ -897,7 +939,7 @@
   }
 }
 
-DI void phaseFinal(const Params& p) {
+DI void phaseFinal(CPar& p) {
   const int tid = otid(), lane = tid & 63;
   const int gw = blockIdx.x * 4 + (tid >> 6), nw = gridDim.x * 4;
   for (int row = gw; row < MT; row += nw) {
@@ -917,41 +959,41 @@
   }
 }
 
-__global__ void __launch_bounds__(256, 2) hybrid_megakernel(Params p) {
+__global__ void __launch_bounds__(256, 2) hybrid_megakernel(Params p_unused) {
   cg::grid_group grid = cg::this_grid();
   __shared__ __attribute__((aligned(16))) unsigned char smem[SMEM_BYTES];
   __shared__ uint4 xb_words;
   if (threadIdx.x == 0) xb_words = make_uint4(0u, 0u, 0u, 0u);
   __syncthreads();
-  XcdBarrier xb = xcd_barrier_post(p.bar, (volatile LAS unsigned*)&xb_words);
-  phase0(p, smem);
+  XcdBarrier xb = xcd_barrier_post(((unsigned*)(PP().ws + OFF_bar)), (volatile LAS unsigned*)&xb_words);
+  phase0(PP(), smem);
   grid.sync();
   _Pragma("unroll 1") for (int l = 0; l < 2; ++l) {
-    phaseA0(p, l);
+    phaseA0(PP(), l);
     xcd_barrier(xb);
-    phaseA1(p, l, smem);
+    phaseA1(PP(), l, smem);
     xcd_barrier(xb);
-    conv_items(p, l);
-    r1_items(p, l, smem);
+    conv_items(PP(), l);
+    r1_items(PP(), l, smem);
     xcd_barrier(xb);
     for (int rep = 0; rep < REP_B2; ++rep)
     for (int it = vblock(); it < 1024 + 1024 + 2048 + 256 + 512 + 4096; it += gridDim.x) {
-      if (it < 1024) r2_item<false>(p, l, it);
-      else if (it < 2048) { const int i = it - 1024; attn_item<false>(p, l, false, i >> 7, (i >> 6) & 1, i & 63, smem); }
-      else if (it < 4096) { const int i = it - 2048; attn_item<true>(p, l, false, i >> 8, (i >> 6) & 3, i & 63, smem); }
-      else if (it < 4352) { const int i = it - 4096; attn_item<false>(p, l, true, i >> 3, (i >> 2) & 1, i & 3, smem); }
-      else if (it < 4864) { const int i = it - 4352; attn_item<true>(p, l, true, i >> 4, (i >> 2) & 3, i & 3, smem); }
-      else r2_item<true>(p, l, it - 4864);
+      if (it < 1024) r2_item<false>(PP(), l, it);
+      else if (it < 2048) { const int i = it - 1024; attn_item<false>(PP(), l, false, i >> 7, (i >> 6) & 1, i & 63, smem); }
+      else if (it < 4096) { const int i = it - 2048; attn_item<true>(PP(), l, false, i >> 8, (i >> 6) & 3, i & 63, smem); }
+      else if (it < 4352) { const int i = it - 4096; attn_item<false>(PP(), l, true, i >> 3, (i >> 2) & 1, i & 3, smem); }
+      else if (it < 4864) { const int i = it - 4352; attn_item<true>(PP(), l, true, i >> 4, (i >> 2) & 3, i & 3, smem); }
+      else r2_item<true>(PP(), l, it - 4864);
     }
     xcd_barrier(xb);
-    for (int it = vblock(); it < 1280; it += gridDim.x) r3_item(p, l, it, smem);
+    for (int it = vblock(); it < 1280; it += gridDim.x) r3_item(PP(), l, it, smem);
     xcd_barrier(xb);
-    phaseC(p, l, smem);
+    phaseC(PP(), l, smem);
     xcd_barrier(xb);
-    phaseD(p, l, smem);
+    phaseD(PP(), l, smem);
     xcd_barrier(xb);
   }
-  phaseFinal(p);
+  phaseFinal(PP());
 }
 
 extern "C" void kernel_launch(void* const* d_in, const int* in_sizes, int n_in, void* d_out, int out_size, void* d_ws, size_t ws_size,
@@ -970,31 +1012,10 @@
   const float** fin = (const float**)&p.x_prompt;
   for (int i = 0; i < 23; ++i) fin[i] = (const float*)d_in[i];
   p.out = (float*)d_out;
-  unsigned char* wsp = (unsigned char*)d_ws;
-  size_t off = 0;
-  auto take = [&](size_t bytes) { void* r = wsp + off; off += (bytes + 255) & ~(size_t)255; return r; };
-  p.WinT = (u16*)take(2ull * 3840 * 1024 * 2);
-  p.WgT = (u16*)take(2ull * 4096 * 1024 * 2);
-  p.WbT = (u16*)take(2ull * 1024 * 1024 * 2);
-  p.WoT = (u16*)take(2ull * 1024 * 1024 * 2);
-  p.mod = (float*)take(2ull * 9 * 3072 * 4);
-  p.rope = (float*)take(64ull * 16 * 2 * 4);
-  p.H = (u16*)take((size_t)MT * 1024 * 2);
-  p.Z = (u16*)take((size_t)MT * INW * 2);
-  p.KG = (u16*)take(8ull * NKL * 128 * 2);
-  p.VtG = (u16*)take(8ull * 2 * 64 * NKL * 2);
-  p.KD = (u16*)take(8ull * NKL * 256 * 2);
-  p.VtD = (u16*)take(8ull * 4 * 64 * NKL * 2);
-  p.VtGc = (u16*)take(32ull * 2 * 64 * 256 * 2);
-  p.VtDc = (u16*)take(32ull * 4 * 64 * 256 * 2);
-  p.VtRc = (u16*)take(32ull * 4 * 64 * 256 * 2);
-  p.VtRl = (u16*)take(8ull * 4 * 64 * 4096 * 2);
-  p.U = (float*)take(1280ull * 2 * 4096 * 4);
-  p.SinT = (u16*)take(1280ull * 2 * 4096 * 2);
-  p.Y = (u16*)take((size_t)MT * 1024 * 2);
-  p.bar = (unsigned*)take(XCD_BAR_WORDS * 4);
+  p.ws = (unsigned char*)d_ws;
+  const size_t off = WS_NEED;
   if (off > ws_size) { fprintf(stderr, "workspace too small: need %zu have %zu\n", off, ws_size); return; }
-  (void)hipMemsetAsync(p.bar, 0, XCD_BAR_WORDS * 4, stream);
+  (void)hipMemsetAsync(p.ws + OFF_bar, 0, XCD_BAR_WORDS * 4, stream);
   void* args[] = {&p};
   hipError_t e = hipLaunchCooperativeKernel((void*)hybrid_megakernel, dim3(grid_blocks), dim3(256), args, 0, stream);
   if (e != hipSuccess) fprintf(stderr, "cooperative launch failed: %s (grid %d)\n", hipGetErrorString(e), grid_blocks);
```
